# Kernel tuning notes

Hardware: AMD Instinct MI355X
Metric: run time of the kernel (lower is better)

## Reference

```python
"""Two layers of a hybrid diffusion / flow-matching backbone over latent tokens with a context prefix.

Each layer: adaLN-modulated RMSNorm -> one combined input projection whose columns are split into
three parallel head groups (bidirectional RG-LRU, bidirectional Mamba-2 SSD, differential attention
with 2-D axial rotary) -> concatenation over head groups -> one output projection -> gated residual;
then adaLN-modulated RMSNorm -> SwiGLU FFN -> gated residual. Context tokens share all layer weights,
are modulated by c_ctx instead of c, and read only context tokens; latent tokens read context and
latent tokens. A final RMSNorm is applied to the latent stream.

Inputs:  x (BATCH, SEQ, D_MODEL), c (BATCH, D_MODEL), ctx (BATCH, CTX_LEN, D_MODEL), c_ctx (D_MODEL,),
         per-layer parameters stacked along a leading DEPTH axis.
Output:  (BATCH, SEQ, D_MODEL) latent stream.
"""
import math
import jax
import jax.numpy as jnp
from jax import lax
import numpy as np

D_MODEL = 1024
BATCH = 16
SEQ = 2048
DEPTH = 2

CTX_LEN = 256
GRID_W = 64
NORM_EPS = 1e-6

D_MIX = D_MODEL
RG_WIDTH = D_MIX // 4
SSD_WIDTH = D_MIX // 4
DA_WIDTH = D_MIX - RG_WIDTH - SSD_WIDTH

RG_HEADS = 4
RG_BLOCK = RG_WIDTH // RG_HEADS
RG_CONV = 4
RG_C = 8.0

SSD_HEADDIM = 64
SSD_HEADS = SSD_WIDTH // SSD_HEADDIM
SSD_GROUPS = 2
SSD_STATE = 64
SSD_CONV = 4
SSD_CHUNK = 128
SSD_XBC = SSD_WIDTH + 2 * SSD_GROUPS * SSD_STATE

DA_HEADS = 4
DA_HEAD_DIM = DA_WIDTH // (2 * DA_HEADS)
DA_V_DIM = 2 * DA_HEAD_DIM
ROPE_BASE = 10000.0
Q_BLOCK = 128

D_FF = ((8 * D_MODEL + 3 * 256 - 1) // (3 * 256)) * 256

IN_SIZES = (RG_WIDTH, RG_WIDTH, SSD_WIDTH, SSD_XBC, 2 * SSD_HEADS, DA_WIDTH, DA_WIDTH, DA_HEADS * DA_V_DIM)
D_IN = sum(IN_SIZES)
IN_OFFSETS = tuple(int(v) for v in np.cumsum(IN_SIZES)[:-1])


F32 = jnp.float32


def rmsnorm(x, g):
    xf = x.astype(F32)
    y = xf * lax.rsqrt(jnp.mean(xf * xf, axis=-1, keepdims=True) + NORM_EPS)
    return (y * g.astype(F32)).astype(x.dtype)


def modulate(x, shift, scale):
    return x * (1 + scale) + shift


def dwconv_centred(x, w, b):
    k = w.shape[0]
    y = lax.conv_general_dilated(x, w[:, None, :], window_strides=(1,),
                                 padding=[(k // 2, k - 1 - k // 2)],
                                 dimension_numbers=("NWC", "WIO", "NWC"),
                                 feature_group_count=x.shape[-1])
    return y + b


def swiglu(x, w_gate, w_up, w_down):
    return (jax.nn.silu(x @ w_gate) * (x @ w_up)) @ w_down


def blockdiag(x, w, b):
    xs = x.reshape(x.shape[:-1] + (RG_HEADS, RG_BLOCK))
    return jnp.einsum("blhi,hij->blhj", xs, w).reshape(x.shape) + b


def rglru_coeffs(xc, w_a, b_a, w_x, b_x, lam):
    r = jax.nn.sigmoid(blockdiag(xc, w_a, b_a).astype(F32))
    i = jax.nn.sigmoid(blockdiag(xc, w_x, b_x).astype(F32))
    log_a = -RG_C * r * jax.nn.softplus(-lam.astype(F32))
    a = jnp.exp(log_a)
    bx = jnp.sqrt(-jnp.expm1(2.0 * log_a)) * (i * xc.astype(F32))
    return a, bx


def linear_scan(a, bx, h0, reverse):
    def combine(left, right):
        a_l, b_l = left
        a_r, b_r = right
        return a_l * a_r, a_r * b_l + b_r
    a_cum, h = lax.associative_scan(combine, (a, bx), axis=1, reverse=reverse)
    return h + a_cum * h0[:, None, :]


def rglru_mixer(x_ctx, g_ctx, x_lat, g_lat, conv_w, conv_b, w_a, b_a, w_x, b_x, lam, need_ctx):
    xc_ctx = dwconv_centred(x_ctx, conv_w, conv_b)
    xc_lat = dwconv_centred(x_lat, conv_w, conv_b)
    h_ctx_sum = 0.0
    h_lat_sum = 0.0
    for direction, rev in enumerate((False, True)):
        a_c, b_c = rglru_coeffs(xc_ctx, w_a[direction], b_a[direction], w_x[direction], b_x[direction], lam[direction])
        h_c = linear_scan(a_c, b_c, jnp.zeros_like(b_c[:, 0]), rev)
        h_end = h_c[:, 0] if rev else h_c[:, -1]
        a_l, b_l = rglru_coeffs(xc_lat, w_a[direction], b_a[direction], w_x[direction], b_x[direction], lam[direction])
        h_lat_sum = h_lat_sum + linear_scan(a_l, b_l, h_end, rev)
        if need_ctx:
            h_ctx_sum = h_ctx_sum + h_c
    y_lat = (h_lat_sum * jax.nn.gelu(g_lat.astype(F32))).astype(x_lat.dtype)
    y_ctx = (h_ctx_sum * jax.nn.gelu(g_ctx.astype(F32))).astype(x_ctx.dtype) if need_ctx else None
    return y_ctx, y_lat


def segsum(a):
    t = a.shape[-1]
    a_rep = jnp.broadcast_to(a[..., :, None], a.shape + (t,))
    strict = jnp.tril(jnp.ones((t, t), dtype=bool), -1)
    cs = jnp.cumsum(jnp.where(strict, a_rep, 0.0), axis=-2)
    return jnp.where(jnp.tril(jnp.ones((t, t), dtype=bool)), cs, -jnp.inf)


def ssd_scan(x, dt, a_neg, bm, cm, h0):
    b, L, H, P = x.shape
    n_state = bm.shape[-1]
    nc = L // SSD_CHUNK
    xd = (x * dt[..., None]).reshape(b, nc, SSD_CHUNK, H, P)
    bc = bm.reshape(b, nc, SSD_CHUNK, H, n_state)
    cc = cm.reshape(b, nc, SSD_CHUNK, H, n_state)
    a_dt = (dt * a_neg).reshape(b, nc, SSD_CHUNK, H).transpose(0, 3, 1, 2)
    a_cs = jnp.cumsum(a_dt, axis=-1)
    decay = jnp.exp(segsum(a_dt))
    scores = jnp.einsum("bclhn,bcshn->bhcls", cc, bc) * decay
    y_diag = jnp.einsum("bhcls,bcshp->bclhp", scores, xd)
    decay_states = jnp.exp(a_cs[..., -1:] - a_cs)
    states = jnp.einsum("bclhn,bhcl,bclhp->bchpn", bc, decay_states, xd)
    states = jnp.concatenate([h0[:, None], states], axis=1)
    chunk_a = jnp.pad(a_cs[..., -1], ((0, 0), (0, 0), (1, 0)))
    decay_chunk = jnp.exp(segsum(chunk_a))
    new_states = jnp.einsum("bhzc,bchpn->bzhpn", decay_chunk, states)
    entry_states, final_state = new_states[:, :-1], new_states[:, -1]
    y_off = jnp.einsum("bclhn,bchpn,bhcl->bclhp", cc, entry_states, jnp.exp(a_cs))
    return (y_diag + y_off).reshape(b, L, H, P), final_state


def gated_group_rmsnorm(y, z, g):
    b, n = z.shape[:2]
    v = y.reshape(b, n, SSD_WIDTH) * jax.nn.silu(z.astype(F32))
    v = v.reshape(b, n, SSD_GROUPS, SSD_WIDTH // SSD_GROUPS)
    v = v * lax.rsqrt(jnp.mean(v * v, axis=-1, keepdims=True) + NORM_EPS)
    return (v.reshape(b, n, SSD_WIDTH) * g.astype(F32)).astype(z.dtype)


def ssd_mixer(z_ctx, xbc_ctx, dt_ctx, z_lat, xbc_lat, dt_lat, conv_w, conv_b, dt_bias, a_log, d_skip, norm_g, need_ctx):
    def prep(xbc, dt_raw):
        xbc = jax.nn.silu(dwconv_centred(xbc, conv_w, conv_b)).astype(F32)
        b, n = xbc.shape[:2]
        xs, bm, cm = jnp.split(xbc, (SSD_WIDTH, SSD_WIDTH + SSD_GROUPS * SSD_STATE), axis=-1)
        xs = xs.reshape(b, n, SSD_HEADS, SSD_HEADDIM)
        rep = SSD_HEADS // SSD_GROUPS
        bm = jnp.repeat(bm.reshape(b, n, SSD_GROUPS, SSD_STATE), rep, axis=2)
        cm = jnp.repeat(cm.reshape(b, n, SSD_GROUPS, SSD_STATE), rep, axis=2)
        dts = jax.nn.softplus(dt_raw.astype(F32).reshape(b, n, 2, SSD_HEADS) + dt_bias.astype(F32))
        return xs, bm, cm, dts

    xs_c, b_c, c_c, dt_c = prep(xbc_ctx, dt_ctx)
    xs_l, b_l, c_l, dt_l = prep(xbc_lat, dt_lat)
    dsk = d_skip.astype(F32)[:, None]
    y_c = xs_c * dsk
    y_l = xs_l * dsk
    bsz = xs_c.shape[0]
    for direction in range(2):
        if direction == 0:
            flip = lambda t: t
        else:
            flip = lambda t: jnp.flip(t, axis=1)
        a_neg = -jnp.exp(a_log[direction].astype(F32))
        h0 = jnp.zeros((bsz, SSD_HEADS, SSD_HEADDIM, SSD_STATE), F32)
        yc_dir, h_ctx_end = ssd_scan(flip(xs_c), flip(dt_c[:, :, direction]), a_neg, flip(b_c), flip(c_c), h0)
        yl_dir, _ = ssd_scan(flip(xs_l), flip(dt_l[:, :, direction]), a_neg, flip(b_l), flip(c_l), h_ctx_end)
        y_l = y_l + flip(yl_dir)
        if need_ctx:
            y_c = y_c + flip(yc_dir)
    out_l = gated_group_rmsnorm(y_l, z_lat, norm_g)
    out_c = gated_group_rmsnorm(y_c, z_ctx, norm_g) if need_ctx else None
    return out_c, out_l


def axial_rope_tables(row, col):
    half = DA_HEAD_DIM // 2
    inv_freq = jnp.power(ROPE_BASE, -jnp.arange(0, half, 2, dtype=F32) / half)
    ang_r = row.astype(F32)[:, None] * inv_freq
    ang_c = col.astype(F32)[:, None] * inv_freq
    return jnp.cos(ang_r), jnp.sin(ang_r), jnp.cos(ang_c), jnp.sin(ang_c)


def rotate(x, cos, sin):
    x1, x2 = jnp.split(x, 2, axis=-1)
    return jnp.concatenate([x1 * cos - x2 * sin, x1 * sin + x2 * cos], axis=-1)


def apply_axial_rope(x, rope):
    cos_r, sin_r, cos_c, sin_c = (t[:, None, None, :] for t in rope)
    xf = x.astype(F32)
    half = DA_HEAD_DIM // 2
    out = jnp.concatenate([rotate(xf[..., :half], cos_r, sin_r), rotate(xf[..., half:], cos_c, sin_c)], axis=-1)
    return out.astype(x.dtype)


def diff_attn_core(q, k, v, lam):
    s = jnp.einsum("bqhcd,bkhcd->bhcqk", q, k).astype(F32)
    p = jax.nn.softmax(s, axis=-1)
    w = (p[:, :, 0] - lam * p[:, :, 1]).astype(v.dtype)
    return jnp.einsum("bhqk,bkhd->bqhd", w, v)


def diff_attn_mixer(q_ctx, k_ctx, v_ctx, q_lat, k_lat, v_lat, rope, lam_vec, subln_g, layer_idx, need_ctx):
    b, n = q_lat.shape[:2]
    m = q_ctx.shape[1]
    scale = DA_HEAD_DIM ** -0.5
    kc = k_ctx.reshape(b, m, DA_HEADS, 2, DA_HEAD_DIM)
    vc = v_ctx.reshape(b, m, DA_HEADS, DA_V_DIM)
    ql = apply_axial_rope(q_lat.reshape(b, n, DA_HEADS, 2, DA_HEAD_DIM), rope) * scale
    kl = apply_axial_rope(k_lat.reshape(b, n, DA_HEADS, 2, DA_HEAD_DIM), rope)
    vl = v_lat.reshape(b, n, DA_HEADS, DA_V_DIM)
    lam_init = 0.8 - 0.6 * math.exp(-0.3 * layer_idx)
    lv = lam_vec.astype(F32)
    lam = jnp.exp(jnp.sum(lv[0] * lv[1])) - jnp.exp(jnp.sum(lv[2] * lv[3])) + lam_init
    k_all = jnp.concatenate([kl, kc], axis=1)
    v_all = jnp.concatenate([vl, vc], axis=1)
    nb = n // Q_BLOCK
    q_blocks = ql.reshape(b, nb, Q_BLOCK, DA_HEADS, 2, DA_HEAD_DIM).swapaxes(0, 1)
    o_blocks = lax.map(lambda qb: diff_attn_core(qb, k_all, v_all, lam), q_blocks)
    o_lat = o_blocks.swapaxes(0, 1).reshape(b, n, DA_HEADS, DA_V_DIM)

    def finish(o):
        return (rmsnorm(o, subln_g) * (1.0 - lam_init)).reshape(o.shape[0], o.shape[1], DA_WIDTH)

    y_lat = finish(o_lat)
    if need_ctx:
        qc = q_ctx.reshape(b, m, DA_HEADS, 2, DA_HEAD_DIM) * scale
        y_ctx = finish(diff_attn_core(qc, kc, vc, lam))
    else:
        y_ctx = None
    return y_ctx, y_lat


def hybrid_layer(h_ctx, h_lat, mod_ctx, mod_lat, rope, layer_idx, need_ctx,
                 norm1_g, w_in, rg_conv_w, rg_conv_b, rg_w_a, rg_b_a, rg_w_x, rg_b_x, rg_lambda,
                 ssd_conv_w, ssd_conv_b, ssd_dt_bias, ssd_a_log, ssd_d, ssd_norm_g,
                 da_lambda, da_subln_g, w_out, norm2_g, w_gate, w_up, w_down):
    csh1, csc1, cg1, csh2, csc2, cg2 = mod_ctx
    sh1, sc1, g1, sh2, sc2, g2 = mod_lat
    u_ctx = modulate(rmsnorm(h_ctx, norm1_g), csh1, csc1) @ w_in
    u_lat = modulate(rmsnorm(h_lat, norm1_g), sh1, sc1) @ w_in
    rgx_c, rgg_c, sz_c, sxbc_c, sdt_c, q_c, k_c, v_c = jnp.split(u_ctx, IN_OFFSETS, axis=-1)
    rgx_l, rgg_l, sz_l, sxbc_l, sdt_l, q_l, k_l, v_l = jnp.split(u_lat, IN_OFFSETS, axis=-1)

    rg_c, rg_l = rglru_mixer(rgx_c, rgg_c, rgx_l, rgg_l, rg_conv_w, rg_conv_b,
                             rg_w_a, rg_b_a, rg_w_x, rg_b_x, rg_lambda, need_ctx)
    ssd_c, ssd_l = ssd_mixer(sz_c, sxbc_c, sdt_c, sz_l, sxbc_l, sdt_l, ssd_conv_w, ssd_conv_b,
                             ssd_dt_bias, ssd_a_log, ssd_d, ssd_norm_g, need_ctx)
    da_c, da_l = diff_attn_mixer(q_c, k_c, v_c, q_l, k_l, v_l, rope, da_lambda, da_subln_g,
                                 layer_idx, need_ctx)

    mix_lat = jnp.concatenate([rg_l, ssd_l, da_l], axis=-1) @ w_out
    h_lat = h_lat + g1 * mix_lat
    h_lat = h_lat + g2 * swiglu(modulate(rmsnorm(h_lat, norm2_g), sh2, sc2), w_gate, w_up, w_down)
    if need_ctx:
        mix_ctx = jnp.concatenate([rg_c, ssd_c, da_c], axis=-1) @ w_out
        h_ctx = h_ctx + cg1 * mix_ctx
        h_ctx = h_ctx + cg2 * swiglu(modulate(rmsnorm(h_ctx, norm2_g), csh2, csc2), w_gate, w_up, w_down)
    return h_ctx, h_lat


def setup_inputs(seed: int = 0) -> dict:
    key = jax.random.key(seed)
    ks = iter(jax.random.split(key, 48))

    def nrm(shape, scale):
        return jax.random.normal(next(ks), shape, F32) * scale

    def gain(shape):
        return 1.0 + nrm(shape, 0.02)

    a0 = jax.random.uniform(next(ks), (DEPTH, 2, RG_WIDTH), F32, 0.9, 0.999)
    s0 = a0 ** (1.0 / RG_C)
    rg_lambda = jnp.log(s0) - jnp.log1p(-s0)
    dt0 = jnp.exp(jax.random.uniform(next(ks), (DEPTH, 2, SSD_HEADS), F32, math.log(1e-3), math.log(1e-1)))
    ssd_dt_bias = dt0 + jnp.log(-jnp.expm1(-dt0))
    ssd_a_log = jnp.log(jax.random.uniform(next(ks), (DEPTH, 2, SSD_HEADS), F32, 1.0, 16.0))

    return {
        "x": nrm((BATCH, SEQ, D_MODEL), 1.0),
        "c": nrm((BATCH, D_MODEL), 1.0),
        "ctx": nrm((BATCH, CTX_LEN, D_MODEL), 1.0),
        "c_ctx": nrm((D_MODEL,), 1.0),
        "w_mod": nrm((DEPTH, D_MODEL, 6 * D_MODEL), 0.3 * D_MODEL ** -0.5),
        "b_mod": nrm((DEPTH, 6 * D_MODEL), 0.02),
        "norm1_g": gain((DEPTH, D_MODEL)),
        "w_in": nrm((DEPTH, D_MODEL, D_IN), D_MODEL ** -0.5),
        "rg_conv_w": nrm((DEPTH, RG_CONV, RG_WIDTH), RG_CONV ** -0.5),
        "rg_conv_b": nrm((DEPTH, RG_WIDTH), 0.02),
        "rg_w_a": nrm((DEPTH, 2, RG_HEADS, RG_BLOCK, RG_BLOCK), RG_BLOCK ** -0.5),
        "rg_b_a": nrm((DEPTH, 2, RG_WIDTH), 0.02),
        "rg_w_x": nrm((DEPTH, 2, RG_HEADS, RG_BLOCK, RG_BLOCK), RG_BLOCK ** -0.5),
        "rg_b_x": nrm((DEPTH, 2, RG_WIDTH), 0.02),
        "rg_lambda": rg_lambda,
        "ssd_conv_w": nrm((DEPTH, SSD_CONV, SSD_XBC), SSD_CONV ** -0.5),
        "ssd_conv_b": nrm((DEPTH, SSD_XBC), 0.02),
        "ssd_dt_bias": ssd_dt_bias,
        "ssd_a_log": ssd_a_log,
        "ssd_d": gain((DEPTH, SSD_HEADS)),
        "ssd_norm_g": gain((DEPTH, SSD_WIDTH)),
        "da_lambda": nrm((DEPTH, 4, DA_HEAD_DIM), 0.1),
        "da_subln_g": gain((DEPTH, DA_V_DIM)),
        "w_out": nrm((DEPTH, D_MIX, D_MODEL), D_MIX ** -0.5),
        "norm2_g": gain((DEPTH, D_MODEL)),
        "w_gate": nrm((DEPTH, D_MODEL, D_FF), D_MODEL ** -0.5),
        "w_up": nrm((DEPTH, D_MODEL, D_FF), D_MODEL ** -0.5),
        "w_down": nrm((DEPTH, D_FF, D_MODEL), D_FF ** -0.5),
        "final_norm_g": gain((D_MODEL,)),
    }


def reference(x, c, ctx, c_ctx, w_mod, b_mod, norm1_g, w_in, rg_conv_w, rg_conv_b, rg_w_a, rg_b_a,
              rg_w_x, rg_b_x, rg_lambda, ssd_conv_w, ssd_conv_b, ssd_dt_bias, ssd_a_log, ssd_d,
              ssd_norm_g, da_lambda, da_subln_g, w_out, norm2_g, w_gate, w_up, w_down, final_norm_g):
    n = x.shape[1]
    rows = n // GRID_W
    row = jnp.repeat(jnp.arange(rows, dtype=jnp.int32), GRID_W)
    col = jnp.tile(jnp.arange(GRID_W, dtype=jnp.int32), rows)
    rope = axial_rope_tables(row, col)
    h_lat, h_ctx = x, ctx
    for l in range(DEPTH):
        need_ctx = l < DEPTH - 1
        mod_lat = jnp.split((jax.nn.silu(c) @ w_mod[l] + b_mod[l])[:, None, :], 6, axis=-1)
        mod_ctx = jnp.split(jax.nn.silu(c_ctx) @ w_mod[l] + b_mod[l], 6, axis=-1)
        h_ctx, h_lat = hybrid_layer(
            h_ctx, h_lat, mod_ctx, mod_lat, rope, l, need_ctx,
            norm1_g[l], w_in[l], rg_conv_w[l], rg_conv_b[l], rg_w_a[l], rg_b_a[l], rg_w_x[l], rg_b_x[l],
            rg_lambda[l], ssd_conv_w[l], ssd_conv_b[l], ssd_dt_bias[l], ssd_a_log[l], ssd_d[l],
            ssd_norm_g[l], da_lambda[l], da_subln_g[l], w_out[l], norm2_g[l], w_gate[l], w_up[l], w_down[l])
    return rmsnorm(h_lat, final_norm_g)
```

## Files before the change

kernel.hip:

```cpp
#include <hip/hip_runtime.h>
#include <hip/hip_cooperative_groups.h>
#include <cstdio>
#include <cstdint>
namespace cg = cooperative_groups;

#define LAS __attribute__((address_space(3)))
#define DI __device__ __forceinline__
typedef unsigned short bf16_t;
typedef short bf16x8 __attribute__((ext_vector_type(8)));
typedef short s16x4 __attribute__((ext_vector_type(4)));
typedef float f32x4 __attribute__((ext_vector_type(4)));
typedef float f32x2 __attribute__((ext_vector_type(2)));
typedef float f32x16 __attribute__((ext_vector_type(16)));
typedef unsigned u32x4 __attribute__((ext_vector_type(4)));
typedef unsigned u32x2 __attribute__((ext_vector_type(2)));

constexpr int DM = 1024, NB = 16, SEQ = 2048, CTXL = 256;
constexpr int M_LAT = NB * SEQ, M_CTX = NB * CTXL, M_ALL = M_LAT + M_CTX;
constexpr int NU = 2816, DFF = 2816, NGU = 5632, DIN = 2824;
constexpr int C_RGX = 0, C_RGG = 256, C_SZ = 512, C_XBC = 768, C_Q = 1280, C_K = 1792, C_V = 2304;
constexpr float EPS = 1e-6f;
constexpr float QSCALE = 0.125f * 1.4426950408889634f;
enum { I_X = 0, I_C, I_CTX, I_CCTX, I_WMOD, I_BMOD, I_N1G, I_WIN, I_RGCW, I_RGCB, I_RGWA, I_RGBA, I_RGWX, I_RGBX, I_RGLAM, I_SCW, I_SCB, I_SDTB, I_SALOG,
       I_SD, I_SNG, I_DALAM, I_DASG, I_WOUT, I_N2G, I_WGATE, I_WUP, I_WDOWN, I_FNG, N_IN };

constexpr size_t MiB = 1u << 20;
constexpr size_t WS_MOD = 1 * MiB;
constexpr size_t WS_BIAS_IN = 2 * MiB;
constexpr size_t WS_BIAS_DT = 2 * MiB + 512 * 1024;
constexpr size_t WS_BIAS_GU = 3 * MiB;
constexpr size_t WS_ROPE = 4 * MiB;
constexpr size_t WS_WDT = 4 * MiB + 64 * 1024;
constexpr size_t WS_DT = 5 * MiB;
constexpr size_t WS_ROWPART = 8 * MiB;
constexpr size_t ROWPART_STRIDE = (size_t)M_ALL * 16;
constexpr size_t WS_W = 20 * MiB;
constexpr size_t W_LAYER = 24 * MiB, W_IN = 0, W_OUT = 5 * MiB + 512 * 1024, W_GU = 7 * MiB + 512 * 1024, W_DOWN = 18 * MiB + 512 * 1024;
constexpr size_t WS_CS = 68 * MiB;
constexpr size_t WS_DTS = 70 * MiB;
constexpr size_t WS_HCTX = 426 * MiB;
constexpr size_t WS_HB = 84 * MiB;
constexpr size_t WS_U = 156 * MiB;
constexpr size_t WS_MIX = 354 * MiB;
constexpr size_t WS_RGS = 426 * MiB;
constexpr size_t WS_XBCA = 444 * MiB;
constexpr size_t WS_XC = 480 * MiB;
constexpr size_t WS_END = 498 * MiB;
constexpr int LDS_BYTES = 147456;
constexpr int REP_P0 = 1, REP_P1 = 1, REP_P2 = 1, REP_P4 = 1; constexpr bool P2_SKIP_SSD_ON_REP = false, P2_SKIP_ATT_ON_REP = false, P2_SKIP_RG_ON_REP = false;

struct Args { const float* in[N_IN]; float* out; unsigned char* ws; };
typedef const unsigned char __attribute__((address_space(4)))* kptr_t;
struct KA {
    kptr_t kb;
    __device__ __forceinline__ const float* in(int i) const { return *(const float* const __attribute__((address_space(4)))*)(kb + 8 * i); }
    __device__ __forceinline__ float* out() const { return *(float* const __attribute__((address_space(4)))*)(kb + 8 * N_IN); }
    __device__ __forceinline__ unsigned char* ws() const { return *(unsigned char* const __attribute__((address_space(4)))*)(kb + 8 * (N_IN + 1)); }
};
__device__ __forceinline__ KA ka_fresh() { kptr_t p = (kptr_t)__builtin_amdgcn_kernarg_segment_ptr(); asm volatile("" : "+s"(p)); return KA{p}; }

DI unsigned cvt_pk_bf16(float lo, float hi) { unsigned r; asm volatile("v_cvt_pk_bf16_f32 %0, %1, %2" : "=v"(r) : "v"(lo), "v"(hi)); return r; }
DI unsigned f2bf(float f) { unsigned u = __builtin_bit_cast(unsigned, f); return (u + 0x7fffu + ((u >> 16) & 1u)) >> 16; }
DI float bf2f(unsigned v) { return __builtin_bit_cast(float, v << 16); }
DI float bflo(unsigned w) { return __builtin_bit_cast(float, w << 16); }
DI float bfhi(unsigned w) { return __builtin_bit_cast(float, w & 0xffff0000u); }
DI float sigmoidf_(float x) { return 1.0f / (1.0f + __expf(-x)); }
DI float siluf_(float x) { return x / (1.0f + __expf(-x)); }
DI float log1p_small(float e) { return e < 1e-3f ? e * (1.0f - 0.5f * e) : __logf(1.0f + e); }
DI float softplusf_(float x) { return fmaxf(x, 0.f) + log1p_small(__expf(-fabsf(x))); }
DI float neg_expm1(float x) { return x > -0.02f ? -x * (1.0f + x * (0.5f + x * 0.16666667f)) : 1.0f - __expf(x); }
DI float gelu_tanh(float x) { const float u = 0.7978845608028654f * (x + 0.044715f * x * x * x); return x / (1.0f + __expf(-2.0f * u)); }
DI float uniformf(float v) { return __builtin_bit_cast(float, __builtin_amdgcn_readfirstlane(__builtin_bit_cast(int, v))); }
DI float wave_sum(float v) {
#pragma unroll
    for (int o = 1; o < 64; o <<= 1) v += __shfl_xor(v, o);
    return v;
}
DI int crow(int r, int hi) { return (r & 3) + 8 * (r >> 2) + 4 * hi; }
#define LDS_WAIT() asm volatile("s_waitcnt lgkmcnt(0)" ::: "memory")
DI int lane_fresh() { int r; asm volatile("v_mbcnt_lo_u32_b32 %0, -1, 0\n\tv_mbcnt_hi_u32_b32 %0, -1, %0" : "=v"(r)); return r; }
DI int launder_s(int x) { asm volatile("" : "+s"(x)); return x; }
DI int launder(int x) { asm volatile("" : "+v"(x)); return x; }

namespace pg8 {
#define PG8_LAS __attribute__((address_space(3)))
constexpr int BM = 256, BK = 64, HALF = 128, HTB = HALF * BK * 2, STAGE_BYTES = 8 * HTB, NXCD = 8, WGM = 8;
__host__ __device__ __forceinline__ int lds_byte(int r, int c) { const int st = (r >> 4) * 2 + (c >> 5), rr = r & 15, cc = c & 31, ob = rr * 64 + cc * 2; return st * 1024 + (ob ^ (((ob >> 9) & 1) << 5)); }
__host__ __device__ __forceinline__ void stage_rc(int b, int& R, int& C) { const int st = b / 1024, sb = b % 1024, swz = sb ^ (((sb >> 9) & 1) << 5); R = (st >> 1) * 16 + swz / 64; C = (st & 1) * 32 + (swz % 64) / 2; }
__host__ __device__ __forceinline__ int perm32(int rho) { const int n = rho >> 4, i = rho & 15; return 8 * (i >> 2) + 4 * n + (i & 3); }
struct Unit { int pm, pn; };
struct Gemm { const bf16_t* A; const bf16_t* Bt; int K; };

struct TileOrder {
    int nM, nN, nwg, G, c, n2;
    __device__ void init(int nM_, int nN_, int G_, int c_, int n2_) { nM = nM_; nN = nN_; nwg = nM * nN; G = G_; c = c_; n2 = n2_; }
    __device__ bool next(int i, Unit& u) const {
        const int L = i * G + c;
        if (L < nwg) {
            int wgid = L; { const int q = nwg / NXCD, r = nwg % NXCD, xcd = wgid % NXCD, off = wgid / NXCD; wgid = (xcd < r ? xcd * (q + 1) : r * (q + 1) + (xcd - r) * q) + off; }
            const int nig = WGM * nN, gid = wgid / nig, fm = gid * WGM, gsz = (nM - fm) < WGM ? (nM - fm) : WGM;
            u.pm = fm + ((wgid % nig) % gsz); u.pn = (wgid % nig) / gsz; return true;
        }
        const int L2 = L - nwg;
        if (L2 < n2) { u.pm = 128 + (L2 & 15); const int ci = L2 >> 4; u.pn = ci == 0 ? 0 : (ci < 3 ? ci + 2 : ci + 4); return true; }
        return false;
    }
};

template <class Epi, bool ALIGN_EPI>
__device__ __forceinline__ void gemm_phase(PG8_LAS unsigned char* lds, const Gemm g, const TileOrder& S, const Epi& E, const int wave_id) {
    const int lane = lane_fresh(), wid = launder_s(wave_id), tid = wid * 64 + lane, wr = wid >> 2, wc = wid & 3, fr = lane & 15, fq = lane >> 4;
    const int K = g.K, nt = K / BK;
    unsigned voffA[2], voffB[2];
#pragma unroll
    for (int i = 0; i < 2; ++i) { int R, C; stage_rc(tid * 16 + i * 8192, R, C); const int Rb = (R & ~31) + perm32(R & 31);
        voffA[i] = (unsigned)(R * K + C) * 2u; voffB[i] = (unsigned)(Rb * K + C) * 2u; }
    const size_t kstep = (size_t)(BK * 2);
    const size_t hstep = (size_t)HALF * K * 2;
    const size_t tstep = 2 * hstep;
    const unsigned ldsw = (unsigned)wid * 1024u;
    const int aoff = lds_byte(wr * 64 + fr, fq * 8), boff = lds_byte(wc * 32 + fr, fq * 8);
#define PG8_SA(b, h) (((b) * 2 + (h)) * HTB)
#define PG8_SB(b, h) ((4 + (b) * 2 + (h)) * HTB)
#define PG8_STAGE(bufoff, gbase, voff) do { _Pragma("unroll") for (int _i = 0; _i < 2; ++_i) \
        __builtin_amdgcn_global_load_lds((const unsigned*)((const char*)(gbase) + (voff)[_i]), (PG8_LAS unsigned*)(lds + (bufoff) + ldsw + _i * 8192), 16, 0, 0); } while (0)
#define PG8_LDA(dst, b, h) do { _Pragma("unroll") for (int m = 0; m < 4; ++m) _Pragma("unroll") for (int k = 0; k < 2; ++k) dst[m][k] = *(const PG8_LAS bf16x8*)(lds + PG8_SA(b, h) + aoff + m * 2048 + k * 1024); } while (0)
#define PG8_LDB(dst, b, h) do { _Pragma("unroll") for (int n = 0; n < 2; ++n) _Pragma("unroll") for (int k = 0; k < 2; ++k) dst[n][k] = *(const PG8_LAS bf16x8*)(lds + PG8_SB(b, h) + boff + n * 2048 + k * 1024); } while (0)
#define PG8_MMA(ai, bj, At, Bt) do { __builtin_amdgcn_s_setprio(1); _Pragma("unroll") for (int m = 0; m < 4; ++m) _Pragma("unroll") for (int n = 0; n < 2; ++n) _Pragma("unroll") for (int k = 0; k < 2; ++k) \
        acc[ai][bj][m][n] = __builtin_amdgcn_mfma_f32_16x16x32_bf16(Bt[n][k], At[m][k], acc[ai][bj][m][n], 0, 0, 0); __builtin_amdgcn_s_setprio(0); } while (0)
#define PG8_WAIT_V(n) asm volatile("s_waitcnt vmcnt(" #n ")" ::: "memory")
#define PG8_WAIT_L(n) asm volatile("s_waitcnt lgkmcnt(" #n ")" ::: "memory")
#define PG8_BAR __builtin_amdgcn_s_barrier()
#define PG8_SCHED __builtin_amdgcn_sched_barrier(0)
    Unit cur, nxt; int ui = 0;
    if (!S.next(0, cur)) return;
    f32x4 acc[2][2][4][2];
#pragma unroll
    for (int a = 0; a < 2; ++a)
#pragma unroll
        for (int b = 0; b < 2; ++b)
#pragma unroll
            for (int m = 0; m < 4; ++m)
#pragma unroll
                for (int n = 0; n < 2; ++n) acc[a][b][m][n] = (f32x4){0.f, 0.f, 0.f, 0.f};
    bf16x8 At[4][2], B0[2][2], B1[2][2];
    const char* cA = (const char*)g.A + (size_t)cur.pm * tstep; const char* cB = (const char*)g.Bt + (size_t)cur.pn * tstep;
    PG8_STAGE(PG8_SB(0, 0), cB, voffB); PG8_STAGE(PG8_SB(0, 1), cB + hstep, voffB); PG8_STAGE(PG8_SA(0, 0), cA, voffA); PG8_STAGE(PG8_SA(0, 1), cA + hstep, voffA);
    if (wr == 1) PG8_BAR;
    PG8_WAIT_V(2); PG8_BAR;
    PG8_STAGE(PG8_SB(1, 0), cB + kstep, voffB); PG8_STAGE(PG8_SA(1, 0), cA + kstep, voffA); PG8_STAGE(PG8_SB(1, 1), cB + hstep + kstep, voffB);
    PG8_WAIT_V(6); PG8_BAR;
    for (;;) {
        const bool has_next = S.next(ui + 1, nxt);
        const char* nA = has_next ? (const char*)g.A + (size_t)nxt.pm * tstep : cA; const char* nB = has_next ? (const char*)g.Bt + (size_t)nxt.pn * tstep : cB;
        for (int t = 0; t < nt; t += 2) {
            const bool last = (t == nt - 2);
            const char* a1 = cA + (size_t)(t + 1) * kstep;
            const char* a2 = last ? nA : cA + (size_t)(t + 2) * kstep; const char* b2 = last ? nB : cB + (size_t)(t + 2) * kstep;
            const char* a3 = a2 + kstep; const char* b3 = b2 + kstep;
            PG8_LDB(B0, 0, 0); PG8_LDB(B1, 0, 1); PG8_SCHED; PG8_LDA(At, 0, 0); PG8_STAGE(PG8_SA(1, 1), a1 + hstep, voffA);
            PG8_WAIT_V(8); PG8_WAIT_L(0); PG8_BAR; PG8_MMA(0, 0, At, B0); PG8_MMA(0, 1, At, B1); PG8_BAR; PG8_SCHED;
            PG8_LDA(At, 0, 1); PG8_STAGE(PG8_SB(0, 0), b2, voffB); PG8_STAGE(PG8_SB(0, 1), b2 + hstep, voffB); PG8_STAGE(PG8_SA(0, 0), a2, voffA);
            PG8_WAIT_V(8); PG8_WAIT_L(0); PG8_BAR; PG8_MMA(1, 0, At, B0); PG8_MMA(1, 1, At, B1); PG8_BAR; PG8_SCHED;
            PG8_LDB(B0, 1, 0); PG8_LDB(B1, 1, 1); PG8_SCHED; PG8_LDA(At, 1, 0); PG8_STAGE(PG8_SA(0, 1), a2 + hstep, voffA);
            PG8_WAIT_V(8); PG8_WAIT_L(0); PG8_BAR; PG8_MMA(0, 0, At, B0); PG8_MMA(0, 1, At, B1); PG8_BAR; PG8_SCHED;
            PG8_LDA(At, 1, 1); PG8_STAGE(PG8_SB(1, 0), b3, voffB); PG8_STAGE(PG8_SB(1, 1), b3 + hstep, voffB); PG8_STAGE(PG8_SA(1, 0), a3, voffA);
            PG8_WAIT_V(8); PG8_WAIT_L(0); PG8_BAR; PG8_MMA(1, 0, At, B0); PG8_MMA(1, 1, At, B1); PG8_BAR; PG8_SCHED;
        }
        if constexpr (ALIGN_EPI) { if (wr == 0) PG8_BAR; }
        E(acc, cur, wr, wc, fr, fq);
        if (!has_next) break;
#pragma unroll
        for (int a = 0; a < 2; ++a)
#pragma unroll
            for (int b = 0; b < 2; ++b)
#pragma unroll
                for (int m = 0; m < 4; ++m)
#pragma unroll
                    for (int n = 0; n < 2; ++n) acc[a][b][m][n] = (f32x4){0.f, 0.f, 0.f, 0.f};
        cur = nxt; cA = nA; cB = nB; ++ui;
        if constexpr (ALIGN_EPI) { if (wr == 1) PG8_BAR; }
    }
    PG8_WAIT_V(0);
    if constexpr (!ALIGN_EPI) { if (wr == 0) PG8_BAR; }
    PG8_BAR;
#undef PG8_SA
#undef PG8_SB
#undef PG8_STAGE
#undef PG8_LDA
#undef PG8_LDB
#undef PG8_MMA
#undef PG8_WAIT_V
#undef PG8_WAIT_L
#undef PG8_BAR
#undef PG8_SCHED
}

DI float row_rstd(const float* rowpart, int row) {
    const f32x4* rp = (const f32x4*)(rowpart + (size_t)row * 16);
    const f32x4 a = rp[0], b = rp[1], c = rp[2], d = rp[3];
    const float s = ((a.x + a.y) + (a.z + a.w)) + ((b.x + b.y) + (b.z + b.w)) + ((c.x + c.y) + (c.z + c.w)) + ((d.x + d.y) + (d.z + d.w));
    return 1.0f / sqrtf(s * (1.0f / DM) + EPS);
}

struct EpiIn {
    bf16_t* U; const float* rowpart; const float* bias; const float* rope;
    __device__ __forceinline__ void operator()(const f32x4 (&acc)[2][2][4][2], const Unit& u, int wr, int wc, int fr, int fq) const {
        const bool isctx = u.pm >= 128; const int bidx = isctx ? 16 : (u.pm >> 3);
        const int kind = (u.pn == 5 || u.pn == 6) ? 1 : ((u.pn == 7 || u.pn == 8) ? 2 : 0);
        const bool dorope = (kind != 0) && !isctx;
        const float osc = (kind == 1) ? QSCALE : 1.0f;
        const int colb = u.pn * BM + wc * 32 + 8 * fq;
        const float* bp = bias + (size_t)bidx * NU + colb;
        f32x4 bv[2][2];
#pragma unroll
        for (int bj = 0; bj < 2; ++bj)
#pragma unroll
            for (int n = 0; n < 2; ++n) bv[bj][n] = *(const f32x4*)(bp + bj * HALF + 4 * n);
#pragma unroll
        for (int ai = 0; ai < 2; ++ai)
#pragma unroll
            for (int m = 0; m < 4; ++m) {
                const int row = u.pm * BM + ai * HALF + wr * 64 + m * 16 + fr;
                const float rstd = row_rstd(rowpart, row);
                f32x4 cs[4];
                if (dorope) { const int t = row & (SEQ - 1); const int pos = (wc & 1) ? (t & 63) : (t >> 6);
                    const f32x4* rp = (const f32x4*)(rope + (size_t)(pos * 16 + 8 * (fq & 1)) * 2);
                    cs[0] = rp[0]; cs[1] = rp[1]; cs[2] = rp[2]; cs[3] = rp[3]; }
                bf16_t* rowp = U + (size_t)row * NU + colb;
#pragma unroll
                for (int bj = 0; bj < 2; ++bj) {
                    f32x4 v0 = acc[ai][bj][m][0] * rstd + bv[bj][0], v1 = acc[ai][bj][m][1] * rstd + bv[bj][1];
                    if (kind != 0) {
                        float x[8] = {v0[0], v0[1], v0[2], v0[3], v1[0], v1[1], v1[2], v1[3]};
#pragma unroll
                        for (int i = 0; i < 8; ++i) {
                            const float p = __shfl_xor(x[i], 32);
                            if (dorope) { const float co = cs[i >> 1][(i & 1) * 2], si = cs[i >> 1][(i & 1) * 2 + 1];
                                x[i] = (fq < 2) ? (x[i] * co - p * si) : (p * si + x[i] * co); }
                            x[i] *= osc;
                        }
                        v0 = (f32x4){x[0], x[1], x[2], x[3]}; v1 = (f32x4){x[4], x[5], x[6], x[7]};
                    }
                    u32x4 w; w.x = cvt_pk_bf16(v0[0], v0[1]); w.y = cvt_pk_bf16(v0[2], v0[3]); w.z = cvt_pk_bf16(v1[0], v1[1]); w.w = cvt_pk_bf16(v1[2], v1[3]);
                    *(u32x4*)(rowp + bj * HALF) = w;
                }
                asm volatile("" ::: "memory");
            }
    }
};

struct EpiRes {
    const float* hin_lat; const float* hin_ctx; float* hout_lat; float* hout_ctx;
    const float* gate;
    bf16_t* HBo; const float* gnext; const float* scnext;
    float* rowpart;
    __device__ __forceinline__ void operator()(const f32x4 (&acc)[2][2][4][2], const Unit& u, int wr, int wc, int fr, int fq) const {
        const bool isctx = u.pm >= 128; const int bidx = isctx ? 16 : (u.pm >> 3);
        const int colb = u.pn * BM + wc * 32 + 8 * fq;
        f32x4 gv[2][2], gm[2][2];
#pragma unroll
        for (int bj = 0; bj < 2; ++bj)
#pragma unroll
            for (int n = 0; n < 2; ++n) {
                gv[bj][n] = *(const f32x4*)(gate + (size_t)bidx * 6144 + colb + bj * HALF + 4 * n);
                if (HBo) { const f32x4 g = *(const f32x4*)(gnext + colb + bj * HALF + 4 * n), s = *(const f32x4*)(scnext + (size_t)bidx * 6144 + colb + bj * HALF + 4 * n); gm[bj][n] = g * (s + 1.0f); }
                else gm[bj][n] = (f32x4){0.f, 0.f, 0.f, 0.f};
            }
#pragma unroll
        for (int ai = 0; ai < 2; ++ai)
#pragma unroll
            for (int m = 0; m < 4; ++m) {
                const int row = u.pm * BM + ai * HALF + wr * 64 + m * 16 + fr;
                const float* hi_ = isctx ? hin_ctx + (size_t)(row - M_LAT) * DM : hin_lat + (size_t)row * DM;
                float* ho_ = isctx ? hout_ctx + (size_t)(row - M_LAT) * DM : hout_lat + (size_t)row * DM;
                float ss = 0.f;
#pragma unroll
                for (int bj = 0; bj < 2; ++bj) {
                    const int col = colb + bj * HALF;
                    const f32x4 h0 = *(const f32x4*)(hi_ + col), h1 = *(const f32x4*)(hi_ + col + 4);
                    const f32x4 n0 = h0 + gv[bj][0] * acc[ai][bj][m][0], n1 = h1 + gv[bj][1] * acc[ai][bj][m][1];
                    *(f32x4*)(ho_ + col) = n0; *(f32x4*)(ho_ + col + 4) = n1;
                    ss += (n0[0] * n0[0] + n0[1] * n0[1]) + (n0[2] * n0[2] + n0[3] * n0[3]) + (n1[0] * n1[0] + n1[1] * n1[1]) + (n1[2] * n1[2] + n1[3] * n1[3]);
                    if (HBo) { const f32x4 p0 = n0 * gm[bj][0], p1 = n1 * gm[bj][1];
                        u32x4 w; w.x = cvt_pk_bf16(p0[0], p0[1]); w.y = cvt_pk_bf16(p0[2], p0[3]); w.z = cvt_pk_bf16(p1[0], p1[1]); w.w = cvt_pk_bf16(p1[2], p1[3]);
                        *(u32x4*)(HBo + (size_t)row * DM + col) = w; }
                }
                ss += __shfl_xor(ss, 16); ss += __shfl_xor(ss, 32);
                if (fq == 0) rowpart[(size_t)row * 16 + u.pn * 4 + wc] = ss;
                asm volatile("" ::: "memory");
            }
    }
};

struct EpiGLU {
    bf16_t* HID; const float* rowpart; const float* bias;
    __device__ __forceinline__ void operator()(const f32x4 (&acc)[2][2][4][2], const Unit& u, int wr, int wc, int fr, int fq) const {
        const bool isctx = u.pm >= 128; const int bidx = isctx ? 16 : (u.pm >> 3);
        const float* bp = bias + (size_t)bidx * NGU + u.pn * BM + wc * 32 + 8 * fq;
        f32x4 bv[2][2];
#pragma unroll
        for (int bj = 0; bj < 2; ++bj)
#pragma unroll
            for (int n = 0; n < 2; ++n) bv[bj][n] = *(const f32x4*)(bp + bj * HALF + 4 * n);
#pragma unroll
        for (int ai = 0; ai < 2; ++ai)
#pragma unroll
            for (int m = 0; m < 4; ++m) {
                const int row = u.pm * BM + ai * HALF + wr * 64 + m * 16 + fr;
                const float rstd = row_rstd(rowpart, row);
                float o[8];
#pragma unroll
                for (int n = 0; n < 2; ++n) { const f32x4 g = acc[ai][0][m][n] * rstd + bv[0][n], uu = acc[ai][1][m][n] * rstd + bv[1][n];
#pragma unroll
                    for (int e = 0; e < 4; ++e) o[4 * n + e] = siluf_(g[e]) * uu[e]; }
                u32x4 w; w.x = cvt_pk_bf16(o[0], o[1]); w.y = cvt_pk_bf16(o[2], o[3]); w.z = cvt_pk_bf16(o[4], o[5]); w.w = cvt_pk_bf16(o[6], o[7]);
                *(u32x4*)(HID + (size_t)row * DFF + u.pn * HALF + wc * 32 + 8 * fq) = w;
                asm volatile("" ::: "memory");
            }
    }
};
}

DI void transpose_item(const float* W, int ldw, int col0, bf16_t* WT, int K, int dstrow0, int k0, LAS float* scr, int lane) {
#pragma unroll 8
    for (int i = 0; i < 32; ++i) { const int kk = 2 * i + (lane >> 5); scr[kk * 33 + (lane & 31)] = W[(size_t)(k0 + kk) * ldw + col0 + (lane & 31)]; }
    LDS_WAIT();
    const int c = lane & 7;
#pragma unroll
    for (int j = 0; j < 4; ++j) { const int n = (lane >> 3) + 8 * j; const LAS float* s = scr + (8 * c) * 33 + n;
        u32x4 o; o.x = f2bf(s[0]) | (f2bf(s[33]) << 16); o.y = f2bf(s[2 * 33]) | (f2bf(s[3 * 33]) << 16); o.z = f2bf(s[4 * 33]) | (f2bf(s[5 * 33]) << 16); o.w = f2bf(s[6 * 33]) | (f2bf(s[7 * 33]) << 16);
        *(u32x4*)(WT + (size_t)(dstrow0 + n) * K + k0 + 8 * c) = o; }
    LDS_WAIT();
}

DI void gemv17(LAS float* A, LAS float* red, const float* W, int ldw, int col0, int ncols, float* out, int ldo, int oc0, const float* addv, int tid) {
    const int col = tid & 63, ks = tid >> 6;
    float acc[17];
#pragma unroll
    for (int b = 0; b < 17; ++b) acc[b] = 0.f;
    const float* wp = W + (size_t)(ks * 128) * ldw + col0 + (col < ncols ? col : 0);
    for (int k4 = 0; k4 < 32; ++k4) {
        const float w0 = wp[0], w1 = wp[ldw], w2 = wp[2 * (size_t)ldw], w3 = wp[3 * (size_t)ldw]; wp += 4 * (size_t)ldw;
#pragma unroll
        for (int b = 0; b < 17; ++b) { const f32x4 a = *(const LAS f32x4*)(A + b * 1024 + ks * 128 + k4 * 4); acc[b] += (a.x * w0 + a.y * w1) + (a.z * w2 + a.w * w3); }
    }
#pragma unroll
    for (int b = 0; b < 17; ++b) red[(ks * 17 + b) * 64 + col] = acc[b];
    __syncthreads();
    for (int o = tid; o < 17 * 64; o += 512) { const int b = o >> 6, cc = o & 63;
        if (cc < ncols) { float s = 0.f;
#pragma unroll
            for (int k = 0; k < 8; ++k) s += red[(k * 17 + b) * 64 + cc];
            if (addv) s += addv[cc];
            out[(size_t)b * ldo + oc0 + cc] = s; } }
    __syncthreads();
}

DI int swz128(int row, int piece) { return row * 128 + ((piece ^ ((row >> 1) & 7)) << 4); }
DI int tr64_st(int k, int c) { const int kk = (k & ~0xC) | ((k & 4) << 1) | ((k & 8) >> 1); return ((kk >> 3) * 2 + (c >> 5)) * 512 + ((kk & 7) * 32 + (c & 31)) * 2; }
DI int tr_rd_base(int lane) { return ((lane & 3) << 3) | (((lane >> 2) & 3) << 6) | (((lane >> 4) & 1) << 5) | (((lane >> 5) & 1) << 8); }
template <int OFF> DI s16x4 tr_read_g(int vb) { s16x4 r; asm volatile("ds_read_b64_tr_b16 %0, %1 offset:%2" : "=&v"(r) : "v"(vb), "i"(OFF) : "memory"); return r; }
#define PKV(L, H) (bf16x8){L[0], L[1], L[2], L[3], H[0], H[1], H[2], H[3]}
#define PK4G(P, BASE, OUT) do { unsigned a0 = cvt_pk_bf16(P[BASE + 0], P[BASE + 1]), a1 = cvt_pk_bf16(P[BASE + 2], P[BASE + 3]);   \
    unsigned b0 = cvt_pk_bf16(P[BASE + 4], P[BASE + 5]), b1 = cvt_pk_bf16(P[BASE + 6], P[BASE + 7]);                              \
    auto r0 = __builtin_amdgcn_permlane32_swap(a0, b0, false, false); auto r1 = __builtin_amdgcn_permlane32_swap(a1, b1, false, false); \
    u32x4 w = {r0[0], r1[0], r0[1], r1[1]}; OUT = __builtin_bit_cast(bf16x8, w); } while (0)

DI void rg_unit(const KA a, LAS unsigned char* lds, int l, int b, int hd, int half, int tid_in) {
    const int tid_u = launder(tid_in);
    const int lane_u = tid_u & 63, wid = __builtin_amdgcn_readfirstlane(tid_u >> 6);
    LAS unsigned char* XCT = lds;
    LAS float* AA = (LAS float*)(lds + 32768);
    LAS float* BX = (LAS float*)(lds + 65536);
    LAS bf16_t* GT = (LAS bf16_t*)(lds + 98304);
    LAS bf16_t* RT = (LAS bf16_t*)(lds + 114688);
    LAS float* SUB = (LAS float*)(lds + 131072);
    LAS float* START = SUB + 1024;
    LAS float* CARRY = START + 512;
    unsigned char* ws = a.ws();
    const bf16_t* U = (const bf16_t*)(ws + WS_U); const bf16_t* XC = (const bf16_t*)(ws + WS_XC); bf16_t* RGS = (bf16_t*)(ws + WS_RGS); bf16_t* MIX = (bf16_t*)(ws + WS_MIX);
    const int chb = hd * 64 + 32 * half;
    for (int dir = 0; dir < 2; ++dir) {
        const int cj = 32 * half + (lane_u & 31), hi0 = lane_u >> 5;
        const float* wa = a.in(I_RGWA) + (size_t)((l * 2 + dir) * 4 + hd) * 4096;
        const float* wx = a.in(I_RGWX) + (size_t)((l * 2 + dir) * 4 + hd) * 4096;
        bf16x8 wfa[4], wfx[4];
#pragma unroll
        for (int ks = 0; ks < 4; ++ks) {
            u32x4 pa, px;
#pragma unroll
            for (int jj = 0; jj < 4; ++jj) { const int i0 = 16 * ks + 8 * hi0 + 2 * jj;
                pa[jj] = f2bf(wa[i0 * 64 + cj]) | (f2bf(wa[(i0 + 1) * 64 + cj]) << 16);
                px[jj] = f2bf(wx[i0 * 64 + cj]) | (f2bf(wx[(i0 + 1) * 64 + cj]) << 16); }
            wfa[ks] = __builtin_bit_cast(bf16x8, pa); wfx[ks] = __builtin_bit_cast(bf16x8, px);
        }
        const float ba = a.in(I_RGBA)[(size_t)(l * 2 + dir) * 256 + hd * 64 + cj], bxb = a.in(I_RGBX)[(size_t)(l * 2 + dir) * 256 + hd * 64 + cj];
        const float sp8 = -8.0f * softplusf_(-a.in(I_RGLAM)[(size_t)(l * 2 + dir) * 256 + hd * 64 + cj]);
        if (tid_u < 32) CARRY[tid_u] = 0.f;
#define RG_ROWBASE(blk) ((blk) == 0 ? M_LAT + b * CTXL : b * SEQ + (dir ? 8 - (blk) : (blk) - 1) * 256)
#define RG_DMA_XC(blk) do { const int rb_ = RG_ROWBASE(blk); _Pragma("unroll") for (int k_ = 0; k_ < 4; ++k_) { const int row_ = 8 * (4 * wid + k_) + (lane >> 3), pc_ = (lane & 7) ^ ((row_ >> 1) & 7); \
            __builtin_amdgcn_global_load_lds((const unsigned*)(XC + (size_t)(rb_ + row_) * 256 + hd * 64 + 8 * pc_), (LAS unsigned*)(XCT + (4 * wid + k_) * 1024), 16, 0, 0); } } while (0)
        { const int lane = lane_u; RG_DMA_XC(0); }
        for (int blk = 0; blk < 9; ++blk) {
            const int lane = launder(lane_u), r32 = lane & 31, hi = lane >> 5, tid = wid * 64 + lane, c = tid & 31, s = tid >> 5;
            const int rowbase = RG_ROWBASE(blk);
            const bool need = (blk != 0) || (l == 0);
            asm volatile("s_waitcnt vmcnt(0)" ::: "memory"); __syncthreads();
            if (dir == 1 && need) {
#pragma unroll
                for (int k = 0; k < 2; ++k) { const int row = 16 * (2 * wid + k) + (lane >> 2), pc = lane & 3;
                    __builtin_amdgcn_global_load_lds((const unsigned*)(U + (size_t)(rowbase + row) * NU + C_RGG + chb + 8 * pc), (LAS unsigned*)((LAS unsigned char*)GT + (2 * wid + k) * 1024), 16, 0, 0);
                    __builtin_amdgcn_global_load_lds((const unsigned*)(RGS + (size_t)(rowbase + row) * 256 + chb + 8 * pc), (LAS unsigned*)((LAS unsigned char*)RT + (2 * wid + k) * 1024), 16, 0, 0); }
            }
            { f32x16 za = {}, zx = {}; const int row = 32 * wid + r32;
#pragma unroll
              for (int ks = 0; ks < 4; ++ks) { const bf16x8 af = *(const LAS bf16x8*)(XCT + swz128(row, 2 * ks + hi));
                  za = __builtin_amdgcn_mfma_f32_32x32x16_bf16(af, wfa[ks], za, 0, 0, 0); zx = __builtin_amdgcn_mfma_f32_32x32x16_bf16(af, wfx[ks], zx, 0, 0, 0); }
#pragma unroll
              for (int i = 0; i < 16; ++i) { const int tt = 32 * wid + crow(i, hi);
                  const float xcv = bf2f(*(const LAS bf16_t*)(XCT + swz128(tt, cj >> 3) + (cj & 7) * 2));
                  const float r = sigmoidf_(za[i] + ba), ig = sigmoidf_(zx[i] + bxb);
                  const float la = sp8 * r;
                  AA[tt * 32 + r32] = __expf(la); BX[tt * 32 + r32] = sqrtf(neg_expm1(2.0f * la)) * (ig * xcv); } }
            __syncthreads();
            if (blk + 1 < 9) RG_DMA_XC(blk + 1);
            { float Ap = 1.f, Hh = 0.f;
#pragma unroll
              for (int k = 0; k < 16; ++k) { const int tt = 16 * s + (dir ? 15 - k : k); const float av = AA[tt * 32 + c], bv = BX[tt * 32 + c]; Hh = av * Hh + bv; Ap *= av; }
              SUB[(s * 32 + c) * 2] = Ap; SUB[(s * 32 + c) * 2 + 1] = Hh; }
            __syncthreads();
            if (tid < 32) { float carry = CARRY[tid];
#pragma unroll
                for (int si = 0; si < 16; ++si) { const int s2 = dir ? 15 - si : si; START[s2 * 32 + tid] = carry; carry = SUB[(s2 * 32 + tid) * 2] * carry + SUB[(s2 * 32 + tid) * 2 + 1]; }
                CARRY[tid] = carry; }
            if (blk + 1 < 9) asm volatile("s_waitcnt vmcnt(4)" ::: "memory"); else asm volatile("s_waitcnt vmcnt(0)" ::: "memory");
            __syncthreads();
            { float h = START[s * 32 + c];
#pragma unroll
              for (int k = 0; k < 16; ++k) { const int tt = 16 * s + (dir ? 15 - k : k); h = AA[tt * 32 + c] * h + BX[tt * 32 + c];
                  if (need) { const size_t row = (size_t)(rowbase + tt);
                      if (dir == 0) RGS[row * 256 + chb + c] = (bf16_t)f2bf(h);
                      else MIX[row * DM + chb + c] = (bf16_t)f2bf((bf2f(RT[tt * 32 + c]) + h) * gelu_tanh(bf2f(GT[tt * 32 + c]))); } } }
        }
        asm volatile("s_waitcnt vmcnt(0)" ::: "memory"); __syncthreads();
#undef RG_ROWBASE
#undef RG_DMA_XC
    }
}

DI void ssd_unit(const KA a, LAS unsigned char* lds, int l, int b, int head, int dir, int tid_in) {
    const int tid_u = launder(tid_in);
    const int lane_u = tid_u & 63, wid = __builtin_amdgcn_readfirstlane(tid_u >> 6);
    LAS unsigned char* BD = lds + 98304; LAS unsigned char* HL = lds + 114688;
    unsigned char* ws = a.ws();
    const bf16_t* XA = (const bf16_t*)(ws + WS_XBCA); const float* CS = (const float*)(ws + WS_CS); const float* DTS = (const float*)(ws + WS_DTS);
    float* YS = (float*)(ws + WS_HB) + (size_t)dir * M_ALL * 256;
    const int grp = head >> 1, j8 = dir * 4 + head;
    const int lb = wid >> 1, ph = wid & 1;
    const int pb = (wid >> 1) & 1, nb = wid & 1;
    f32x16 Hreg = {};
    for (int i = tid_u; i < 2048; i += 512) ((LAS unsigned*)HL)[i] = 0u;
#define SSD_CHUNK(c) ((c) < 2 ? 256 + b * 2 + (dir ? 1 - (c) : (c)) : b * 16 + (dir ? 17 - (c) : (c) - 2))
#define SSD_DMA(c, buf) do { const int ci_ = SSD_CHUNK(c); const int row0_ = 128 * ci_; LAS unsigned char* db_ = lds + (buf) * 49152; \
        _Pragma("unroll") for (int e_ = 0; e_ < 2; ++e_) { \
            { const int srow_ = 8 * (2 * wid + e_) + (lane >> 3), pc_ = (lane & 7) ^ ((srow_ >> 1) & 7); const int grow_ = dir ? row0_ + 127 - srow_ : row0_ + srow_; \
              const bf16_t* src_ = XA + (size_t)grow_ * 512 + 256 + grp * 64 + 8 * pc_; \
              __builtin_amdgcn_global_load_lds((const unsigned*)src_, (LAS unsigned*)(db_ + (2 * wid + e_) * 1024), 16, 0, 0); \
              __builtin_amdgcn_global_load_lds((const unsigned*)(src_ + 128), (LAS unsigned*)(db_ + 16384 + (2 * wid + e_) * 1024), 16, 0, 0); } \
            { const int kk_ = 8 * (2 * wid + e_) + ((lane & 31) >> 2), k_ = (kk_ & ~0xC) | ((kk_ & 4) << 1) | ((kk_ & 8) >> 1), col_ = (lane >> 5) * 32 + (lane & 3) * 8; \
              const int grow_ = dir ? row0_ + 127 - k_ : row0_ + k_; \
              __builtin_amdgcn_global_load_lds((const unsigned*)(XA + (size_t)grow_ * 512 + head * 64 + col_), (LAS unsigned*)(db_ + 32768 + (2 * wid + e_) * 1024), 16, 0, 0); } } \
        if (wid < 4) { const float* sp_ = (wid < 2 ? CS : DTS) + ((size_t)ci_ * 8 + j8) * 128 + 64 * (wid & 1) + lane; \
            __builtin_amdgcn_global_load_lds((const unsigned*)sp_, (LAS unsigned*)(lds + 122880 + (buf) * 1024 + (wid >> 1) * 512 + (wid & 1) * 256), 4, 0, 0); } } while (0)
    { const int lane = lane_u; SSD_DMA(0, 0); }
    for (int c = 0; c < 18; ++c) {
        const int lane = launder(lane_u), r32 = lane & 31, hi = lane >> 5, tid = wid * 64 + lane;
        const int buf = c & 1;
        asm volatile("s_waitcnt vmcnt(0)" ::: "memory"); __syncthreads();
        if (c + 1 < 18) SSD_DMA(c + 1, buf ^ 1);
        LAS unsigned char* BT = lds + buf * 49152; LAS unsigned char* CT = BT + 16384; LAS unsigned char* XT = BT + 32768;
        const LAS float* CSL = (const LAS float*)(lds + 122880 + buf * 1024); const LAS float* DTL = CSL + 128;
        const int row0 = 128 * SSD_CHUNK(c);
        const float cs_end = CSL[127];
#pragma unroll
        for (int e = 0; e < 2; ++e) { const int q = tid + 512 * e, sr = q >> 3, p8 = q & 7;
            const u32x4 x = *(const LAS u32x4*)(BT + swz128(sr, p8)); const float f = __expf(cs_end - CSL[sr]) * DTL[sr];
            u32x4 w;
#pragma unroll
            for (int t = 0; t < 4; ++t) w[t] = cvt_pk_bf16(bflo(x[t]) * f, bfhi(x[t]) * f);
            *(LAS u32x4*)(BD + tr64_st(sr, 8 * p8)) = w; }
        {
            f32x16 accy = {}, acco = {};
            const float cs_l = CSL[32 * lb + r32];
            const int xb = (int)(uintptr_t)XT + tr_rd_base(lane) + ph * 512;
            for (int sb = 0; sb <= lb; ++sb) {
                f32x16 g = {};
#pragma unroll
                for (int ks = 0; ks < 4; ++ks) { const bf16x8 bf = *(const LAS bf16x8*)(BT + swz128(32 * sb + r32, 2 * ks + hi)); const bf16x8 cf = *(const LAS bf16x8*)(CT + swz128(32 * lb + r32, 2 * ks + hi));
                    g = __builtin_amdgcn_mfma_f32_32x32x16_bf16(bf, cf, g, 0, 0, 0); }
#pragma unroll
                for (int r = 0; r < 16; ++r) { const int sl = crow(r, hi); const float f = __expf(cs_l - CSL[32 * sb + sl]) * DTL[32 * sb + sl];
                    g[r] = (sb < lb || sl <= r32) ? g[r] * f : 0.f; }
                bf16x8 pa0, pa1; PK4G(g, 0, pa0); PK4G(g, 8, pa1);
                const int xs = xb + sb * 4096;
                const s16x4 l0 = tr_read_g<0>(xs), h0 = tr_read_g<1024>(xs), l1 = tr_read_g<2048>(xs), h1 = tr_read_g<3072>(xs);
                asm volatile("s_waitcnt lgkmcnt(0)" ::: "memory"); __builtin_amdgcn_sched_barrier(0);
                accy = __builtin_amdgcn_mfma_f32_32x32x16_bf16(pa0, PKV(l0, h0), accy, 0, 0, 0);
                accy = __builtin_amdgcn_mfma_f32_32x32x16_bf16(pa1, PKV(l1, h1), accy, 0, 0, 0);
            }
#pragma unroll
            for (int ks = 0; ks < 4; ++ks) { const bf16x8 cf = *(const LAS bf16x8*)(CT + swz128(32 * lb + r32, 2 * ks + hi)); const bf16x8 hf = *(const LAS bf16x8*)(HL + swz128(32 * ph + r32, 2 * ks + hi));
                acco = __builtin_amdgcn_mfma_f32_32x32x16_bf16(cf, hf, acco, 0, 0, 0); }
            if (c >= 2 || l == 0) {
#pragma unroll
                for (int r = 0; r < 16; ++r) { const int ll = 32 * lb + crow(r, hi); const int grow = dir ? row0 + 127 - ll : row0 + ll;
                    YS[(size_t)grow * 256 + head * 64 + 32 * ph + r32] = accy[r] + __expf(CSL[ll]) * acco[r]; }
            }
        }
        __syncthreads();
        if (wid < 4) {
            f32x16 sacc = {};
            const int xa = (int)(uintptr_t)XT + tr_rd_base(lane) + pb * 512, xbd = (int)(uintptr_t)BD + tr_rd_base(lane) + nb * 512;
#pragma unroll
            for (int kq = 0; kq < 4; ++kq) {
                const s16x4 al0 = tr_read_g<0>(xa + kq * 4096), ah0 = tr_read_g<1024>(xa + kq * 4096), al1 = tr_read_g<2048>(xa + kq * 4096), ah1 = tr_read_g<3072>(xa + kq * 4096);
                const s16x4 bl0 = tr_read_g<0>(xbd + kq * 4096), bh0 = tr_read_g<1024>(xbd + kq * 4096), bl1 = tr_read_g<2048>(xbd + kq * 4096), bh1 = tr_read_g<3072>(xbd + kq * 4096);
                asm volatile("s_waitcnt lgkmcnt(0)" ::: "memory"); __builtin_amdgcn_sched_barrier(0);
                sacc = __builtin_amdgcn_mfma_f32_32x32x16_bf16(PKV(al0, ah0), PKV(bl0, bh0), sacc, 0, 0, 0);
                sacc = __builtin_amdgcn_mfma_f32_32x32x16_bf16(PKV(al1, ah1), PKV(bl1, bh1), sacc, 0, 0, 0);
            }
            const float e_end = __expf(cs_end); const int n = 32 * nb + r32;
#pragma unroll
            for (int r = 0; r < 16; ++r) { Hreg[r] = e_end * Hreg[r] + sacc[r]; const int p = 32 * pb + crow(r, hi);
                *(LAS bf16_t*)(HL + swz128(p, n >> 3) + (n & 7) * 2) = (bf16_t)f2bf(Hreg[r]); }
        }
    }
    asm volatile("s_waitcnt vmcnt(0)" ::: "memory"); __syncthreads();
#undef SSD_CHUNK
#undef SSD_DMA
}

DI void ssd_combine_row(const KA a, int l, int row, int lane) {
    unsigned char* ws = a.ws();
    const bf16_t* U = (const bf16_t*)(ws + WS_U); const bf16_t* XA = (const bf16_t*)(ws + WS_XBCA); const float* YS = (const float*)(ws + WS_HB); bf16_t* MIX = (bf16_t*)(ws + WS_MIX);
    const int ch = 4 * lane, head = lane >> 4;
    const u32x2 xx = *(const u32x2*)(XA + (size_t)row * 512 + ch);
    const float xv[4] = {bflo(xx[0]), bfhi(xx[0]), bflo(xx[1]), bfhi(xx[1])};
    const float dsk = a.in(I_SD)[l * 4 + head];
    const f32x4 yf = *(const f32x4*)(YS + (size_t)row * 256 + ch), yb = *(const f32x4*)(YS + (size_t)M_ALL * 256 + (size_t)row * 256 + ch);
    const u32x2 zz = *(const u32x2*)(U + (size_t)row * NU + C_SZ + ch);
    const float z[4] = {bflo(zz[0]), bfhi(zz[0]), bflo(zz[1]), bfhi(zz[1])};
    float o[4]; float ss = 0.f;
#pragma unroll
    for (int e = 0; e < 4; ++e) { const float y = xv[e] * dsk + yf[e] + yb[e]; o[e] = y * siluf_(z[e]); ss += o[e] * o[e]; }
#pragma unroll
    for (int sft = 1; sft < 32; sft <<= 1) ss += __shfl_xor(ss, sft);
    const float rs = 1.0f / sqrtf(ss * (1.0f / 128.0f) + EPS);
    const f32x4 g = *(const f32x4*)(a.in(I_SNG) + (size_t)l * 256 + ch);
    u32x2 w; w.x = cvt_pk_bf16(o[0] * rs * g[0], o[1] * rs * g[1]); w.y = cvt_pk_bf16(o[2] * rs * g[2], o[3] * rs * g[3]);
    *(u32x2*)(MIX + (size_t)row * DM + 256 + ch) = w;
}

DI void preconv_rows(const KA a, int l, int gw, int NGW, int lane) {
    unsigned char* ws = a.ws();
    const bf16_t* U = (const bf16_t*)(ws + WS_U); bf16_t* XA = (bf16_t*)(ws + WS_XBCA); bf16_t* XC = (bf16_t*)(ws + WS_XC);
    float ws8[4][8], bs8[8], wr4[4][4], br4[4];
#pragma unroll
    for (int j = 0; j < 4; ++j) { const f32x4 w0 = *(const f32x4*)(a.in(I_SCW) + (size_t)l * 2048 + j * 512 + 8 * lane), w1 = *(const f32x4*)(a.in(I_SCW) + (size_t)l * 2048 + j * 512 + 8 * lane + 4);
        const f32x4 r0 = *(const f32x4*)(a.in(I_RGCW) + (size_t)l * 1024 + j * 256 + 4 * lane);
#pragma unroll
        for (int e = 0; e < 4; ++e) { ws8[j][e] = w0[e]; ws8[j][4 + e] = w1[e]; wr4[j][e] = r0[e]; } }
    { const f32x4 b0 = *(const f32x4*)(a.in(I_SCB) + (size_t)l * 512 + 8 * lane), b1 = *(const f32x4*)(a.in(I_SCB) + (size_t)l * 512 + 8 * lane + 4), r0 = *(const f32x4*)(a.in(I_RGCB) + (size_t)l * 256 + 4 * lane);
#pragma unroll
      for (int e = 0; e < 4; ++e) { bs8[e] = b0[e]; bs8[4 + e] = b1[e]; br4[e] = r0[e]; } }
    for (int row = gw; row < M_ALL; row += NGW) {
        const bool isctx = row >= M_LAT; const int t = isctx ? (row - M_LAT) & (CTXL - 1) : row & (SEQ - 1); const int seglen = isctx ? CTXL : SEQ;
        float v[8], r[4];
#pragma unroll
        for (int e = 0; e < 8; ++e) v[e] = bs8[e];
#pragma unroll
        for (int e = 0; e < 4; ++e) r[e] = br4[e];
#pragma unroll
        for (int j = 0; j < 4; ++j) { const int ts = t + j - 2;
            if (ts >= 0 && ts < seglen) { const bf16_t* up = U + (size_t)(row + j - 2) * NU;
                const u32x4 x = *(const u32x4*)(up + C_XBC + 8 * lane); const u32x2 y = *(const u32x2*)(up + C_RGX + 4 * lane);
#pragma unroll
                for (int e = 0; e < 4; ++e) { v[2 * e] += ws8[j][2 * e] * bflo(x[e]); v[2 * e + 1] += ws8[j][2 * e + 1] * bfhi(x[e]); }
                r[0] += wr4[j][0] * bflo(y[0]); r[1] += wr4[j][1] * bfhi(y[0]); r[2] += wr4[j][2] * bflo(y[1]); r[3] += wr4[j][3] * bfhi(y[1]); } }
        u32x4 w;
#pragma unroll
        for (int e = 0; e < 4; ++e) w[e] = cvt_pk_bf16(siluf_(v[2 * e]), siluf_(v[2 * e + 1]));
        *(u32x4*)(XA + (size_t)row * 512 + 8 * lane) = w;
        u32x2 w2; w2.x = cvt_pk_bf16(r[0], r[1]); w2.y = cvt_pk_bf16(r[2], r[3]);
        *(u32x2*)(XC + (size_t)row * 256 + 4 * lane) = w2;
    }
}
DI void ssd_chunk_scan(const KA a, int l, int ci, int lane) {
    unsigned char* ws = a.ws();
    const float* DT = (const float*)(ws + WS_DT); float* CS = (float*)(ws + WS_CS); float* DTS = (float*)(ws + WS_DTS);
    const int row0 = 128 * ci;
    const f32x4 d00 = *(const f32x4*)(DT + (size_t)(row0 + 2 * lane) * 8), d01 = *(const f32x4*)(DT + (size_t)(row0 + 2 * lane) * 8 + 4);
    const f32x4 d10 = *(const f32x4*)(DT + (size_t)(row0 + 2 * lane + 1) * 8), d11 = *(const f32x4*)(DT + (size_t)(row0 + 2 * lane + 1) * 8 + 4);
    const float dt0[8] = {d00[0], d00[1], d00[2], d00[3], d01[0], d01[1], d01[2], d01[3]}, dt1[8] = {d10[0], d10[1], d10[2], d10[3], d11[0], d11[1], d11[2], d11[3]};
#pragma unroll
    for (int j = 0; j < 8; ++j) {
        const float an = -__expf(a.in(I_SALOG)[l * 8 + j]);
        const float a0 = dt0[j] * an, a1 = dt1[j] * an;
        float incl = a0 + a1;
#pragma unroll
        for (int d = 1; d < 64; d <<= 1) { const float o = __shfl_up(incl, d); if (lane >= d) incl += o; }
        const float excl = incl - (a0 + a1);
        float* cs = CS + ((size_t)ci * 8 + j) * 128; float* ds = DTS + ((size_t)ci * 8 + j) * 128;
        if (j < 4) { cs[2 * lane] = excl + a0; cs[2 * lane + 1] = incl; ds[2 * lane] = dt0[j]; ds[2 * lane + 1] = dt1[j]; }
        else { const float tot = __shfl(incl, 63);
            cs[127 - 2 * lane] = tot - excl; cs[126 - 2 * lane] = tot - excl - a0; ds[127 - 2 * lane] = dt0[j]; ds[126 - 2 * lane] = dt1[j]; }
    }
}

namespace att {
constexpr int SHM_V = 16384, SHM_K = 16384;
constexpr float THR = 8.0f;
#define KSWZ(row, colB) ((row) * 256 + ((colB) ^ (((row) & 7) << 4)))
#define SBAR() __builtin_amdgcn_sched_barrier(0)
DI int v_st(int k, int c) { const int kk = (k & ~0xC) | ((k & 4) << 1) | ((k & 8) >> 1); return ((kk >> 3) * 4 + (c >> 5)) * 512 + ((kk & 7) * 32 + (c & 31)) * 2; }
DI int v_rd_base(int lane) { return ((lane & 3) << 3) | (((lane >> 2) & 3) << 6) | (((lane >> 4) & 1) << 5) | (((lane >> 5) & 1) << 8); }
constexpr int v_rd_off(int d0, int ks, int half) { return d0 * 512 + ks * 4096 + half * 2048; }
template <int OFF> DI s16x4 tr_read(int vb) { s16x4 r; asm volatile("ds_read_b64_tr_b16 %0, %1 offset:%2" : "=&v"(r) : "v"(vb), "i"(OFF) : "memory"); return r; }

template <int C> DI void qkt(f32x16& p0, f32x16& p1, const LAS char* Ks, const LAS char* Qs, int r32, int hi) {
    p0 = f32x16{}; p1 = f32x16{};
#pragma unroll
    for (int d = 0; d < 4; ++d) { const int d0 = 4 * C + d; const int cb = (d0 * 16 + hi * 8) * 2;
        const bf16x8 b0 = *(const LAS bf16x8*)(Ks + KSWZ(r32, cb));
        const bf16x8 b1 = *(const LAS bf16x8*)(Ks + KSWZ(32 + r32, cb));
        const bf16x8 q = *(const LAS bf16x8*)(Qs + KSWZ(r32, cb));
        p0 = __builtin_amdgcn_mfma_f32_32x32x16_bf16(b0, q, p0, 0, 0, 0);
        p1 = __builtin_amdgcn_mfma_f32_32x32x16_bf16(b1, q, p1, 0, 0, 0); }
}
DI void softmax_tile(f32x16& p0, f32x16& p1, float& m_reg, float& l_reg, float& alpha, bf16x8& pa0, bf16x8& pa1, bf16x8& pa2, bf16x8& pa3) {
    float pmax = p0[0];
#pragma unroll
    for (int r = 1; r < 16; ++r) pmax = fmaxf(pmax, p0[r]);
#pragma unroll
    for (int r = 0; r < 16; ++r) pmax = fmaxf(pmax, p1[r]);
    { auto rr = __builtin_amdgcn_permlane32_swap(__float_as_uint(pmax), __float_as_uint(pmax), false, false); pmax = fmaxf(__uint_as_float(rr[0]), __uint_as_float(rr[1])); }
    if (__builtin_expect(__all(pmax - m_reg <= THR), 1)) { alpha = 1.f; }
    else { const float mn = fmaxf(m_reg, pmax); alpha = __builtin_amdgcn_exp2f(m_reg - mn); m_reg = mn; }
    float ps = 0.f;
#pragma unroll
    for (int r = 0; r < 16; ++r) { p0[r] = __builtin_amdgcn_exp2f(p0[r] - m_reg); ps += p0[r]; }
#pragma unroll
    for (int r = 0; r < 16; ++r) { p1[r] = __builtin_amdgcn_exp2f(p1[r] - m_reg); ps += p1[r]; }
    { auto rr = __builtin_amdgcn_permlane32_swap(__float_as_uint(ps), __float_as_uint(ps), false, false); ps = __uint_as_float(rr[0]) + __uint_as_float(rr[1]); }
    l_reg = l_reg * alpha + ps;
#define PK4(P, BASE, OUT) do { unsigned a0 = cvt_pk_bf16(P[BASE + 0], P[BASE + 1]), a1 = cvt_pk_bf16(P[BASE + 2], P[BASE + 3]);   \
    unsigned b0 = cvt_pk_bf16(P[BASE + 4], P[BASE + 5]), b1 = cvt_pk_bf16(P[BASE + 6], P[BASE + 7]);                              \
    auto r0 = __builtin_amdgcn_permlane32_swap(a0, b0, false, false); auto r1 = __builtin_amdgcn_permlane32_swap(a1, b1, false, false); \
    u32x4 w = {r0[0], r1[0], r0[1], r1[1]}; OUT = __builtin_bit_cast(bf16x8, w); } while (0)
    PK4(p0, 0, pa0); PK4(p0, 8, pa1); PK4(p1, 0, pa2); PK4(p1, 8, pa3);
#undef PK4
}
template <int D0> DI void pv_one(f32x16& oa, f32x16& ob, int vb, const bf16x8 (&pa)[4], const bf16x8 (&pb)[4]) {
    const s16x4 l0 = tr_read<v_rd_off(D0, 0, 0)>(vb), h0 = tr_read<v_rd_off(D0, 0, 1)>(vb), l1 = tr_read<v_rd_off(D0, 1, 0)>(vb), h1 = tr_read<v_rd_off(D0, 1, 1)>(vb);
    const s16x4 l2 = tr_read<v_rd_off(D0, 2, 0)>(vb), h2 = tr_read<v_rd_off(D0, 2, 1)>(vb), l3 = tr_read<v_rd_off(D0, 3, 0)>(vb), h3 = tr_read<v_rd_off(D0, 3, 1)>(vb);
    asm volatile("s_waitcnt lgkmcnt(0)" ::: "memory"); SBAR();
#define PK(L, H) (bf16x8){L[0], L[1], L[2], L[3], H[0], H[1], H[2], H[3]}
    const bf16x8 v0 = PK(l0, h0), v1 = PK(l1, h1), v2 = PK(l2, h2), v3 = PK(l3, h3);
    oa = __builtin_amdgcn_mfma_f32_32x32x16_bf16(pa[0], v0, oa, 0, 0, 0); ob = __builtin_amdgcn_mfma_f32_32x32x16_bf16(pb[0], v0, ob, 0, 0, 0);
    oa = __builtin_amdgcn_mfma_f32_32x32x16_bf16(pa[1], v1, oa, 0, 0, 0); ob = __builtin_amdgcn_mfma_f32_32x32x16_bf16(pb[1], v1, ob, 0, 0, 0);
    oa = __builtin_amdgcn_mfma_f32_32x32x16_bf16(pa[2], v2, oa, 0, 0, 0); ob = __builtin_amdgcn_mfma_f32_32x32x16_bf16(pb[2], v2, ob, 0, 0, 0);
    oa = __builtin_amdgcn_mfma_f32_32x32x16_bf16(pa[3], v3, oa, 0, 0, 0); ob = __builtin_amdgcn_mfma_f32_32x32x16_bf16(pb[3], v3, ob, 0, 0, 0);
#undef PK
}

DI void attn_unit(LAS unsigned char* lds, const bf16_t* __restrict__ U, bf16_t* __restrict__ MIX, int qrow0, int lat0, int nlat, int ctx0, int nctx, int h,
                  float lam, float outscale, const float* __restrict__ subg, int tid_in) {
    const int tid = launder(tid_in);
    const int wid = __builtin_amdgcn_readfirstlane(tid >> 6), lane = tid & 63, r32 = lane & 31, hi = lane >> 5;
    LAS char* V_lds = (LAS char*)lds; LAS char* K_lds = (LAS char*)lds + 2 * SHM_V;
    LAS float* wsf = (LAS float*)(lds + 2 * SHM_V + 2 * SHM_K) + wid * 128;
    LAS char* Qs = (LAS char*)lds + 2 * SHM_V + 2 * SHM_K + 4096 + wid * 8192;
    float mA = -1e30f, lA = 0.f, mB = -1e30f, lB = 0.f;
    f32x16 oA[4] = {}, oB[4] = {};
    { const bf16_t* Qw = U + (size_t)(qrow0 + wid * 32 + r32) * NU + C_Q + h * 128 + hi * 8;
#pragma unroll
      for (int d0 = 0; d0 < 8; ++d0) *(LAS bf16x8*)(Qs + KSWZ(r32, (d0 * 16 + hi * 8) * 2)) = *(const bf16x8*)(Qw + d0 * 16); }
    const int vb0 = (int)(uintptr_t)V_lds + v_rd_base(lane);
    const int NT = nlat + nctx;
    unsigned offK[2], offV[2];
#pragma unroll
    for (int e = 0; e < 2; ++e) { const int row = 8 * wid + 4 * e + (lane >> 4), p = (lane & 15) ^ (row & 7); offK[e] = (unsigned)(row * NU + p * 8) * 2u;
        const int kk = 8 * wid + ((lane & 31) >> 2), k = (kk & ~0xC) | ((kk & 4) << 1) | ((kk & 8) >> 1), col = (2 * e + (lane >> 5)) * 32 + (lane & 3) * 8; offV[e] = (unsigned)(k * NU + col) * 2u; }
    const char* Ubase = (const char*)U + (size_t)h * 256;
#define KROW(j) ((j) < nlat ? lat0 + 64 * (j) : ctx0 + 64 * ((j) - nlat))
#define DMA_TILE(j, bsel) do { const char* tb_ = Ubase + (size_t)KROW(j) * (NU * 2); \
        _Pragma("unroll") for (int e_ = 0; e_ < 2; ++e_) { \
            __builtin_amdgcn_global_load_lds((const unsigned*)(tb_ + C_K * 2 + offK[e_]), (LAS unsigned*)(K_lds + (bsel) * SHM_K + (2 * wid + e_) * 1024), 16, 0, 0); \
            __builtin_amdgcn_global_load_lds((const unsigned*)(tb_ + C_V * 2 + offV[e_]), (LAS unsigned*)(V_lds + (bsel) * SHM_V + (2 * wid + e_) * 1024), 16, 0, 0); } } while (0)
    DMA_TILE(0, 0);
    asm volatile("s_waitcnt vmcnt(0)" ::: "memory"); __syncthreads();
    for (int j = 0; j < NT; ++j) {
        const int bsel = j & 1;
        if (j + 1 < NT) DMA_TILE(j + 1, bsel ^ 1);
        const LAS char* Ks = K_lds + bsel * SHM_K;
        f32x16 p0, p1; bf16x8 pa[4], pb[4]; float alA, alB;
        qkt<0>(p0, p1, Ks, Qs, r32, hi); softmax_tile(p0, p1, mA, lA, alA, pa[0], pa[1], pa[2], pa[3]);
        qkt<1>(p0, p1, Ks, Qs, r32, hi); softmax_tile(p0, p1, mB, lB, alB, pb[0], pb[1], pb[2], pb[3]);
        if (__any(alA < 1.f || alB < 1.f)) {
            if (hi == 0) { wsf[r32] = alA; wsf[32 + r32] = alB; }
            LDS_WAIT();
#pragma unroll
            for (int r = 0; r < 16; ++r) { const float fa = wsf[crow(r, hi)], fb = wsf[32 + crow(r, hi)];
#pragma unroll
                for (int d = 0; d < 4; ++d) { oA[d][r] *= fa; oB[d][r] *= fb; } }
        }
        const int vb = vb0 + bsel * SHM_V;
        pv_one<0>(oA[0], oB[0], vb, pa, pb); pv_one<1>(oA[1], oB[1], vb, pa, pb); pv_one<2>(oA[2], oB[2], vb, pa, pb); pv_one<3>(oA[3], oB[3], vb, pa, pb);
        asm volatile("s_waitcnt vmcnt(0)" ::: "memory"); __syncthreads();
    }
#undef KROW
#undef DMA_TILE
    if (hi == 0) { wsf[64 + r32] = lA; wsf[96 + r32] = lB; }
    LDS_WAIT();
    float ssq[16];
#pragma unroll
    for (int r = 0; r < 16; ++r) { const float ra = __builtin_amdgcn_rcpf(wsf[64 + crow(r, hi)]), rb = lam * __builtin_amdgcn_rcpf(wsf[96 + crow(r, hi)]);
        float s = 0.f;
#pragma unroll
        for (int d = 0; d < 4; ++d) { const float o = oA[d][r] * ra - oB[d][r] * rb; oA[d][r] = o; s += o * o; }
        ssq[r] = s; }
#pragma unroll
    for (int r = 0; r < 16; ++r) {
#pragma unroll
        for (int s = 1; s < 32; s <<= 1) ssq[r] += __shfl_xor(ssq[r], s);
    }
    float gsub[4];
#pragma unroll
    for (int d = 0; d < 4; ++d) gsub[d] = subg[32 * d + r32] * outscale;
#pragma unroll
    for (int r = 0; r < 16; ++r) { const float rs = 1.0f / sqrtf(ssq[r] * (1.0f / 128.0f) + EPS);
        bf16_t* op = MIX + (size_t)(qrow0 + wid * 32 + crow(r, hi)) * DM + 512 + h * 128 + r32;
#pragma unroll
        for (int d = 0; d < 4; ++d) op[32 * d] = (bf16_t)f2bf(oA[d][r] * rs * gsub[d]); }
    __syncthreads();
}
#undef KSWZ
#undef SBAR
}

#define XB_TMO      128
#define XB_XCNT(j)  (256  + 64 * (j))
#define XB_XSUB(j)  (1280 + 64 * (j))
#define XB_XGEN(j)  (2304 + 64 * (j))
#define XB_TOP      3328
#define XB_TOPGEN   3392
#define XCD_BAR_WORDS 3456
#define XB_SPIN_CAP (1u << 20)
DI unsigned xb_ld(unsigned* p)              { return __hip_atomic_load(p, __ATOMIC_RELAXED, __HIP_MEMORY_SCOPE_AGENT); }
DI unsigned xb_add(unsigned* p, unsigned v) { return __hip_atomic_fetch_add(p, v, __ATOMIC_RELAXED, __HIP_MEMORY_SCOPE_AGENT); }
DI unsigned xb_xcc_id() { return (unsigned)__builtin_amdgcn_s_getreg((3 << 11) | 20) & 0xFu; }
#define XB_SPIN(cond, bar) do { unsigned _sp = 0; while (cond) { __builtin_amdgcn_s_sleep(1); \
    if ((++_sp & 255u) == 0u) { if (xb_ld(&(bar)[XB_TMO])) break; if (_sp > XB_SPIN_CAP) { atomicAdd(&(bar)[XB_TMO], 1u); break; } } } } while (0)
struct XcdBarrier { unsigned* bar; unsigned x; volatile LAS unsigned* st; };
DI void xcd_barrier_complete(unsigned* bar, unsigned x, unsigned& nloc, unsigned& nx) {
    const unsigned G = gridDim.x;
    unsigned sum, cnt, mine, sp = 0u;
    for (;;) {
        sum = 0u; cnt = 0u; mine = 0u;
#pragma unroll
        for (unsigned j = 0; j < 16; ++j) { const unsigned c = xb_ld(&bar[XB_XCNT(j)]); sum += c; cnt += (c > 0u) ? 1u : 0u; mine = (j == x) ? c : mine; }
        if (sum == G) break;
        __builtin_amdgcn_s_sleep(1);
        if ((++sp & 255u) == 0u) { if (xb_ld(&bar[XB_TMO])) break; if (sp > XB_SPIN_CAP) { atomicAdd(&bar[XB_TMO], 1u); break; } }
    }
    nloc = mine > 0u ? mine : 1u; nx = cnt > 0u ? cnt : 1u;
}
DI void xcd_barrier(const XcdBarrier& b, int tid) {
    asm volatile("s_waitcnt vmcnt(0)" ::: "memory");
    __syncthreads();
    if (tid == 0) {
        unsigned* bar = b.bar;
        __builtin_amdgcn_s_waitcnt(0);
        unsigned nloc = b.st[0], nx = b.st[1];
        if (nloc == 0u) { xcd_barrier_complete(bar, b.x, nloc, nx); b.st[0] = nloc; b.st[1] = nx; }
        const unsigned old = xb_add(&bar[XB_XSUB(b.x)], 1u);
        const unsigned gen = old / nloc;
        if (old + 1u == (gen + 1u) * nloc) {
            __builtin_amdgcn_fence(__ATOMIC_RELEASE, "agent");
            asm volatile("s_waitcnt vmcnt(0)" ::: "memory");
            const unsigned og = xb_add(&bar[XB_TOP], 1u);
            const unsigned tg = og / nx;
            if (og + 1u == (tg + 1u) * nx) xb_add(&bar[XB_TOPGEN], 1u);
            else XB_SPIN(xb_ld(&bar[XB_TOPGEN]) == tg, bar);
            __builtin_amdgcn_fence(__ATOMIC_ACQUIRE, "agent");
            xb_add(&bar[XB_XGEN(b.x)], 1u);
            asm volatile("s_waitcnt vmcnt(0)" ::: "memory");
        } else {
            XB_SPIN(xb_ld(&bar[XB_XGEN(b.x)]) == gen, bar);
            __builtin_amdgcn_fence(__ATOMIC_ACQUIRE, "agent");
            asm volatile("s_waitcnt vmcnt(0)" ::: "memory");
        }
    }
    __syncthreads();
}

__global__ void __launch_bounds__(512) hybrid_fwd(Args args_unused) {
    extern __shared__ __attribute__((aligned(16))) unsigned char lds_raw[];
    LAS unsigned char* lds = (LAS unsigned char*)lds_raw;
    const int wave0 = __builtin_amdgcn_readfirstlane((int)threadIdx.x >> 6);
    const int G = gridDim.x, bid = blockIdx.x;
    const int vcu = (G % 8 == 0) ? (bid % 8) * (G / 8) + bid / 8 : bid;
    const int NGW = G * 8;
#define PHASE_IDS() const KA a = ka_fresh(); unsigned char* const ws = a.ws(); const int lane = lane_fresh(), wave = launder_s(wave0), tid = wave * 64 + lane, gw = vcu * 8 + wave; (void)tid; (void)gw; (void)ws
    {
        const KA a = ka_fresh(); unsigned* bar = (unsigned*)a.ws(); const unsigned x = (unsigned)__builtin_amdgcn_readfirstlane((int)xb_xcc_id());
        volatile LAS unsigned* st = (volatile LAS unsigned*)(lds + 143360);
        if (threadIdx.x == 0) { st[0] = 0u; st[1] = 0u; (void)xb_add(&bar[XB_XCNT(x)], 1u); }
        __syncthreads();
    }
#define GRID_BAR() do { const KA a_ = ka_fresh(); XcdBarrier xb_; xb_.bar = (unsigned*)a_.ws(); xb_.x = (unsigned)__builtin_amdgcn_readfirstlane((int)xb_xcc_id()); xb_.st = (volatile LAS unsigned*)(lds + 143360); \
        xcd_barrier(xb_, launder_s(wave0) * 64 + lane_fresh()); } while (0)

    {
        PHASE_IDS();
        float* MOD = (float*)(ws + WS_MOD); float* ROPE = (float*)(ws + WS_ROPE); float* WDT = (float*)(ws + WS_WDT);
        LAS float* A = (LAS float*)lds; LAS float* red = (LAS float*)(lds + 73728);
        for (int it = bid; it < 2 * 96; it += G) { const int l = it / 96, cb = it % 96;
            for (int i = tid; i < 17 * 1024; i += 512) { const int b = i >> 10, k = i & 1023; const float cv = b < 16 ? a.in(I_C)[b * 1024 + k] : a.in(I_CCTX)[k]; A[i] = siluf_(cv); }
            __syncthreads();
            gemv17(A, red, a.in(I_WMOD) + (size_t)l * 1024 * 6144, 6144, cb * 64, 64, MOD + (size_t)l * 17 * 6144, 6144, cb * 64, a.in(I_BMOD) + (size_t)l * 6144 + cb * 64, tid);
        }
        LAS float* scr = (LAS float*)(lds + wave * 16384);
        for (int it = gw; it < 2 * 6144; it += NGW) { const int l = it / 6144; int r = it % 6144; unsigned char* wl = ws + WS_W + (size_t)l * W_LAYER;
            if (r < 1408) { const int kb = r / 88, nb = r % 88, n0 = 32 * nb; transpose_item(a.in(I_WIN) + (size_t)l * 1024 * DIN, DIN, n0 < 1280 ? n0 : n0 + 8, (bf16_t*)(wl + W_IN), 1024, n0, 64 * kb, scr, lane); continue; } r -= 1408;
            if (r < 512) { const int kb = r / 32, nb = r % 32; transpose_item(a.in(I_WOUT) + (size_t)l * 1024 * 1024, 1024, 32 * nb, (bf16_t*)(wl + W_OUT), 1024, 32 * nb, 64 * kb, scr, lane); continue; } r -= 512;
            if (r < 2816) { const int kb = r / 176, nb = r % 176, n0 = 32 * nb, pn = n0 >> 8, bj = (n0 >> 7) & 1, j = n0 & 127;
                transpose_item((bj ? a.in(I_WUP) : a.in(I_WGATE)) + (size_t)l * 1024 * DFF, DFF, 128 * pn + j, (bf16_t*)(wl + W_GU), 1024, n0, 64 * kb, scr, lane); continue; } r -= 2816;
            { const int kb = r / 32, nb = r % 32; transpose_item(a.in(I_WDOWN) + (size_t)l * DFF * 1024, 1024, 32 * nb, (bf16_t*)(wl + W_DOWN), DFF, 32 * nb, 64 * kb, scr, lane); }
        }
        const int gt = bid * 512 + tid;
        if (gt < 2 * 8192) { const int l = gt >> 13, j = (gt >> 10) & 7, k = gt & 1023; WDT[gt] = a.in(I_WIN)[(size_t)l * 1024 * DIN + (size_t)k * DIN + 1280 + j]; }
        if (gt < 1024) { const int pos = gt >> 4, j = gt & 15; const float invf = __builtin_amdgcn_exp2f(-(float)j * 0.8304820237218406f); const float ang = (float)pos * invf; ROPE[gt * 2] = __cosf(ang); ROPE[gt * 2 + 1] = __sinf(ang); }
    }
    cg::this_grid().sync();
    {
        PHASE_IDS();
        float* MOD = (float*)(ws + WS_MOD); float* BIAS_IN = (float*)(ws + WS_BIAS_IN); float* BIAS_DT = (float*)(ws + WS_BIAS_DT); float* BIAS_GU = (float*)(ws + WS_BIAS_GU);
        float* ROWPART = (float*)(ws + WS_ROWPART); bf16_t* HB = (bf16_t*)(ws + WS_HB);
        LAS float* A = (LAS float*)lds; LAS float* red = (LAS float*)(lds + 73728);
        for (int it = bid; it < 2 * 133; it += G) { const int l = it / 133, r = it % 133; const int chunk = r < 45 ? 0 : 3;
            for (int i = tid; i < 17 * 1024; i += 512) { const int b = i >> 10, k = i & 1023; A[i] = MOD[(size_t)l * 17 * 6144 + (size_t)b * 6144 + chunk * 1024 + k]; }
            __syncthreads();
            if (r < 44) gemv17(A, red, a.in(I_WIN) + (size_t)l * 1024 * DIN, DIN, (64 * r < 1280 ? 64 * r : 64 * r + 8), 64, BIAS_IN + (size_t)l * 17 * NU, NU, 64 * r, nullptr, tid);
            else if (r == 44) gemv17(A, red, a.in(I_WIN) + (size_t)l * 1024 * DIN, DIN, 1280, 8, BIAS_DT + (size_t)l * 17 * 8, 8, 0, nullptr, tid);
            else { const int n0 = 64 * (r - 45), pn = n0 >> 8, bj = (n0 >> 7) & 1, j = n0 & 127;
                gemv17(A, red, (bj ? a.in(I_WUP) : a.in(I_WGATE)) + (size_t)l * 1024 * DFF, DFF, 128 * pn + j, 64, BIAS_GU + (size_t)l * 17 * NGU, NGU, n0, nullptr, tid); }
        }
        for (int row = gw; row < M_ALL; row += NGW) {
            const bool isctx = row >= M_LAT; const int b = isctx ? 16 : row >> 11;
            const float* xr = isctx ? a.in(I_CTX) + (size_t)(row - M_LAT) * DM : a.in(I_X) + (size_t)row * DM;
            const float* g = a.in(I_N1G); const float* sc = MOD + (size_t)b * 6144 + 1024;
            float ss = 0.f;
#pragma unroll
            for (int j = 0; j < 4; ++j) { const int col = (lane + 64 * j) * 4; const f32x4 v = *(const f32x4*)(xr + col); const f32x4 gg = *(const f32x4*)(g + col), s4 = *(const f32x4*)(sc + col);
                ss += (v.x * v.x + v.y * v.y) + (v.z * v.z + v.w * v.w); const f32x4 p = v * (gg * (s4 + 1.0f));
                u32x2 w; w.x = cvt_pk_bf16(p.x, p.y); w.y = cvt_pk_bf16(p.z, p.w); *(u32x2*)(HB + (size_t)row * DM + col) = w; }
            ss = wave_sum(ss);
            if (lane < 4) { f32x4 o = {0.f, 0.f, 0.f, 0.f}; if (lane == 0) o.x = ss; *(f32x4*)(ROWPART + (size_t)row * 16 + lane * 4) = o; }
        }
    }
    GRID_BAR();

    for (int l = 0; l < 2; ++l) {
        const int nM = (l == 0) ? 144 : 128;
        for (int rep = 0; rep < REP_P1; ++rep) {
            if (rep) GRID_BAR();
            PHASE_IDS();
            bf16_t* HB = (bf16_t*)(ws + WS_HB); float* rp1 = (float*)(ws + WS_ROWPART) + (size_t)(2 * l) * ROWPART_STRIDE;
            pg8::Gemm g{HB, (const bf16_t*)(ws + WS_W + (size_t)l * W_LAYER + W_IN), 1024}; pg8::TileOrder S; S.init(nM, 11, G, bid, l == 0 ? 0 : 112);
            pg8::EpiIn E{(bf16_t*)(ws + WS_U), rp1, (const float*)(ws + WS_BIAS_IN) + (size_t)l * 17 * NU, (const float*)(ws + WS_ROPE)};
            pg8::gemm_phase<pg8::EpiIn, true>(lds, g, S, E, wave0);
            LAS float* WT = (LAS float*)lds;
            const float* WDT = (const float*)(ws + WS_WDT); const float* BIAS_DT = (const float*)(ws + WS_BIAS_DT); float* DT = (float*)(ws + WS_DT);
            for (int i = tid; i < 8192; i += 512) WT[i] = WDT[l * 8192 + i];
            __syncthreads();
            for (int row = gw; row < M_ALL; row += NGW) {
                const bool isctx = row >= M_LAT; const int b = isctx ? 16 : row >> 11;
                float acc[8];
#pragma unroll
                for (int j = 0; j < 8; ++j) acc[j] = 0.f;
#pragma unroll
                for (int kk = 0; kk < 2; ++kk) { const u32x4 x = *(const u32x4*)(HB + (size_t)row * DM + 8 * lane + 512 * kk);
                    const float xf[8] = {bflo(x[0]), bfhi(x[0]), bflo(x[1]), bfhi(x[1]), bflo(x[2]), bfhi(x[2]), bflo(x[3]), bfhi(x[3])};
#pragma unroll
                    for (int j = 0; j < 8; ++j) { const f32x4 w0 = *(const LAS f32x4*)(WT + j * 1024 + 8 * lane + 512 * kk), w1 = *(const LAS f32x4*)(WT + j * 1024 + 8 * lane + 512 * kk + 4);
                        acc[j] += (xf[0] * w0[0] + xf[1] * w0[1]) + (xf[2] * w0[2] + xf[3] * w0[3]) + (xf[4] * w1[0] + xf[5] * w1[1]) + (xf[6] * w1[2] + xf[7] * w1[3]); } }
#pragma unroll
                for (int j = 0; j < 8; ++j) acc[j] = wave_sum(acc[j]);
                const float rstd = pg8::row_rstd(rp1, row);
                float mine = acc[0];
#pragma unroll
                for (int j = 1; j < 8; ++j) mine = (lane == j) ? acc[j] : mine;
                if (lane < 8) { const float raw = mine * rstd + BIAS_DT[(size_t)l * 17 * 8 + b * 8 + lane] + a.in(I_SDTB)[l * 8 + lane]; DT[(size_t)row * 8 + lane] = softplusf_(raw); }
            }
        }
        GRID_BAR();
        {
            PHASE_IDS();
            for (int ci = gw; ci < M_ALL / 128; ci += NGW) ssd_chunk_scan(a, l, ci, lane);
            preconv_rows(a, l, gw, NGW, lane);
        }
        GRID_BAR();
        for (int rep = 0; rep < REP_P2; ++rep) {
            if (rep) GRID_BAR();
            PHASE_IDS();
            const bf16_t* U = (const bf16_t*)(ws + WS_U); bf16_t* MIX = (bf16_t*)(ws + WS_MIX);
            float lam, lam_init;
            { const float* lv = a.in(I_DALAM) + (size_t)l * 256; const float s1 = wave_sum(lv[lane] * lv[64 + lane]), s2 = wave_sum(lv[128 + lane] * lv[192 + lane]);
              lam_init = 0.8f - 0.6f * __expf(-0.3f * (float)l); lam = uniformf(__expf(s1) - __expf(s2) + lam_init); lam_init = uniformf(lam_init); }
            const float* subg = a.in(I_DASG) + (size_t)l * 128;
            for (int u = vcu; u < 1024; u += G) {
                if (u < 128) { if (!(rep && P2_SKIP_SSD_ON_REP)) ssd_unit(a, lds, l, u >> 3, (u >> 1) & 3, u & 1, tid); }
                else if (u < 256) { if (!(rep && P2_SKIP_RG_ON_REP)) rg_unit(a, lds, l, (u - 128) >> 3, ((u - 128) >> 1) & 3, (u - 128) & 1, tid); }
                else if (u < 320) { if (l == 0 && !(rep && P2_SKIP_ATT_ON_REP)) { const int b = (u - 256) >> 2, h = (u - 256) & 3; att::attn_unit(lds, U, MIX, M_LAT + b * CTXL, 0, 0, M_LAT + b * CTXL, 4, h, lam, 1.0f - lam_init, subg, tid); } }
                else if (u >= 512 && !(rep && P2_SKIP_ATT_ON_REP)) { const int aidx = u - 512, bh = aidx >> 3, qb = aidx & 7, b = bh >> 2, h = bh & 3;
                    att::attn_unit(lds, U, MIX, b * SEQ + qb * 256, b * SEQ, 32, M_LAT + b * CTXL, 4, h, lam, 1.0f - lam_init, subg, tid); }
                __syncthreads();
            }
        }
        GRID_BAR();
        {
            PHASE_IDS();
            const int nrows = (l == 0) ? M_ALL : M_LAT;
            for (int row = gw; row < nrows; row += NGW) ssd_combine_row(a, l, row, lane);
        }
        GRID_BAR();
        {
            PHASE_IDS();
            const float* modl = (const float*)(ws + WS_MOD) + (size_t)l * 17 * 6144; float* HCTX = (float*)(ws + WS_HCTX);
            pg8::Gemm g{(const bf16_t*)(ws + WS_MIX), (const bf16_t*)(ws + WS_W + (size_t)l * W_LAYER + W_OUT), 1024}; pg8::TileOrder S; S.init(nM, 4, G, bid, 0);
            pg8::EpiRes E{l == 0 ? a.in(I_X) : (const float*)a.out(), l == 0 ? a.in(I_CTX) : (const float*)HCTX, a.out(), HCTX, modl + 2 * 1024, (bf16_t*)(ws + WS_HB), a.in(I_N2G) + (size_t)l * 1024, modl + 4 * 1024,
                          (float*)(ws + WS_ROWPART) + (size_t)(2 * l + 1) * ROWPART_STRIDE};
            pg8::gemm_phase<pg8::EpiRes, true>(lds, g, S, E, wave0);
        }
        GRID_BAR();
        for (int rep = 0; rep < REP_P4; ++rep) {
            if (rep) GRID_BAR();
            PHASE_IDS();
            pg8::Gemm g{(const bf16_t*)(ws + WS_HB), (const bf16_t*)(ws + WS_W + (size_t)l * W_LAYER + W_GU), 1024}; pg8::TileOrder S; S.init(nM, 22, G, bid, 0);
            pg8::EpiGLU E{(bf16_t*)(ws + WS_U), (const float*)(ws + WS_ROWPART) + (size_t)(2 * l + 1) * ROWPART_STRIDE, (const float*)(ws + WS_BIAS_GU) + (size_t)l * 17 * NGU};
            pg8::gemm_phase<pg8::EpiGLU, true>(lds, g, S, E, wave0);
        }
        GRID_BAR();
        {
            PHASE_IDS();
            const float* MOD = (const float*)(ws + WS_MOD); float* HCTX = (float*)(ws + WS_HCTX);
            pg8::Gemm g{(const bf16_t*)(ws + WS_U), (const bf16_t*)(ws + WS_W + (size_t)l * W_LAYER + W_DOWN), DFF}; pg8::TileOrder S; S.init(nM, 4, G, bid, 0);
            pg8::EpiRes E{(const float*)a.out(), (const float*)HCTX, a.out(), HCTX, MOD + (size_t)l * 17 * 6144 + 5 * 1024, l == 0 ? (bf16_t*)(ws + WS_HB) : nullptr, a.in(I_N1G) + 1024, MOD + (size_t)17 * 6144 + 1024,
                          (float*)(ws + WS_ROWPART) + (size_t)(2 * l + 2) * ROWPART_STRIDE};
            pg8::gemm_phase<pg8::EpiRes, true>(lds, g, S, E, wave0);
        }
        GRID_BAR();
    }
    {
        PHASE_IDS();
        const float* rpf = (const float*)(ws + WS_ROWPART) + (size_t)4 * ROWPART_STRIDE; const float* g = a.in(I_FNG); float* outp = a.out();
        for (int row = gw; row < M_LAT; row += NGW) {
            const float rstd = pg8::row_rstd(rpf, row); float* o = outp + (size_t)row * DM;
#pragma unroll
            for (int j = 0; j < 4; ++j) { const int col = (lane + 64 * j) * 4; const f32x4 v = *(const f32x4*)(o + col), gg = *(const f32x4*)(g + col); *(f32x4*)(o + col) = v * rstd * gg; }
        }
    }
}

extern "C" void kernel_launch(void* const* d_in, const int* in_sizes, int n_in, void* d_out, int out_size, void* d_ws, size_t ws_size, hipStream_t stream) {
    static int grid = 0;
    if (grid == 0) {
        if (n_in != N_IN || in_sizes[0] != M_LAT * DM || out_size != M_LAT * DM || ws_size < WS_END) {
            fprintf(stderr, "kernel_launch: unexpected shapes (n_in %d, in0 %d, out %d, ws %zu); nothing launched\n", n_in, n_in > 0 ? in_sizes[0] : -1, out_size, ws_size); grid = -1; return; }
        int dev = 0, cus = 0, per_cu = 0;
        if (hipGetDevice(&dev) != hipSuccess || hipDeviceGetAttribute(&cus, hipDeviceAttributeMultiprocessorCount, dev) != hipSuccess) { grid = -1; return; }
        if (hipFuncSetAttribute((const void*)hybrid_fwd, hipFuncAttributeMaxDynamicSharedMemorySize, LDS_BYTES) != hipSuccess) { fprintf(stderr, "kernel_launch: hipFuncSetAttribute failed\n"); grid = -1; return; }
        if (hipOccupancyMaxActiveBlocksPerMultiprocessor(&per_cu, (const void*)hybrid_fwd, 512, LDS_BYTES) != hipSuccess || per_cu < 1) { fprintf(stderr, "kernel_launch: occupancy query says %d\n", per_cu); (void)hipGetLastError(); grid = -1; return; }
        grid = cus * (per_cu < 1 ? 1 : 1);
    }
    if (grid < 0) return;
    if (hipMemsetAsync(d_ws, 0, 65536, stream) != hipSuccess) { fprintf(stderr, "kernel_launch: memset failed\n"); return; }
    Args a{};
    for (int i = 0; i < N_IN; ++i) a.in[i] = (const float*)d_in[i];
    a.out = (float*)d_out; a.ws = (unsigned char*)d_ws;
    void* args[] = {&a};
    hipError_t e = hipLaunchCooperativeKernel((const void*)hybrid_fwd, dim3(grid), dim3(512), args, LDS_BYTES, stream);
    if (e != hipSuccess) fprintf(stderr, "kernel_launch: cooperative launch failed: %s (grid %d)\n", hipGetErrorString(e), grid);
}
```

Before: 3.568 ms.

## Prefetch epilogue loads, batch row passes, and overlap weight conversion across phases

Several unrelated changes are bundled. GEMM epilogues now prefetch the residual and rope rows one or two iterations ahead, and gather the per-row norm sums with a shuffle reduction. Row-wise passes (input norm, combine, final norm) process three rows per wave to raise memory-level parallelism. Fast rcp/rsq/sqrt intrinsics replace divisions, barriers in the RG-LRU and SSD chunk loops are moved to overlap DMA with compute, and layer-1 weight conversion and bias work are moved into idle workgroups at the tail of layer-0 GEMM phases. This adds register pressure and slightly lower numerical precision, and the barrier moves risk subtle races.

New measurement: 3.245 ms. 1.1x faster.

```diff
diff --git a/kernel.hip b/kernel.hip
--- a/kernel.hip
+++ b/kernel.hip
@@ -64,12 +64,13 @@
 DI float bf2f(unsigned v) { return __builtin_bit_cast(float, v << 16); }
 DI float bflo(unsigned w) { return __builtin_bit_cast(float, w << 16); }
 DI float bfhi(unsigned w) { return __builtin_bit_cast(float, w & 0xffff0000u); }
-DI float sigmoidf_(float x) { return 1.0f / (1.0f + __expf(-x)); }
-DI float siluf_(float x) { return x / (1.0f + __expf(-x)); }
+DI float rcpf_(float x) { return __builtin_amdgcn_rcpf(x); }
+DI float sigmoidf_(float x) { return rcpf_(1.0f + __expf(-x)); }
+DI float siluf_(float x) { return x * rcpf_(1.0f + __expf(-x)); }
 DI float log1p_small(float e) { return e < 1e-3f ? e * (1.0f - 0.5f * e) : __logf(1.0f + e); }
 DI float softplusf_(float x) { return fmaxf(x, 0.f) + log1p_small(__expf(-fabsf(x))); }
 DI float neg_expm1(float x) { return x > -0.02f ? -x * (1.0f + x * (0.5f + x * 0.16666667f)) : 1.0f - __expf(x); }
-DI float gelu_tanh(float x) { const float u = 0.7978845608028654f * (x + 0.044715f * x * x * x); return x / (1.0f + __expf(-2.0f * u)); }
+DI float gelu_tanh(float x) { const float u = 0.7978845608028654f * (x + 0.044715f * x * x * x); return x * rcpf_(1.0f + __expf(-2.0f * u)); }
 DI float uniformf(float v) { return __builtin_bit_cast(float, __builtin_amdgcn_readfirstlane(__builtin_bit_cast(int, v))); }
 DI float wave_sum(float v) {
 #pragma unroll
@@ -200,7 +201,18 @@
     const f32x4* rp = (const f32x4*)(rowpart + (size_t)row * 16);
     const f32x4 a = rp[0], b = rp[1], c = rp[2], d = rp[3];
     const float s = ((a.x + a.y) + (a.z + a.w)) + ((b.x + b.y) + (b.z + b.w)) + ((c.x + c.y) + (c.z + c.w)) + ((d.x + d.y) + (d.z + d.w));
-    return 1.0f / sqrtf(s * (1.0f / DM) + EPS);
+    return __builtin_amdgcn_rsqf(s * (1.0f / DM) + EPS);
+}
+DI void row_rstd8(const float* rowpart, int row0, int fq, float (&rs)[2][4]) {
+    f32x4 p[2][4];
+#pragma unroll
+    for (int ai = 0; ai < 2; ++ai)
+#pragma unroll
+        for (int m = 0; m < 4; ++m) p[ai][m] = *(const f32x4*)(rowpart + (size_t)(row0 + ai * HALF + m * 16) * 16 + 4 * fq);
+#pragma unroll
+    for (int ai = 0; ai < 2; ++ai)
+#pragma unroll
+        for (int m = 0; m < 4; ++m) { float s = (p[ai][m].x + p[ai][m].y) + (p[ai][m].z + p[ai][m].w); s += __shfl_xor(s, 16); s += __shfl_xor(s, 32); rs[ai][m] = __builtin_amdgcn_rsqf(s * (1.0f / DM) + EPS); }
 }
 
 struct EpiIn {
@@ -212,41 +224,45 @@
         const float osc = (kind == 1) ? QSCALE : 1.0f;
         const int colb = u.pn * BM + wc * 32 + 8 * fq;
         const float* bp = bias + (size_t)bidx * NU + colb;
+        const int row0 = u.pm * BM + wr * 64 + fr;
+        float rs[2][4]; row_rstd8(rowpart, row0, fq, rs);
         f32x4 bv[2][2];
 #pragma unroll
         for (int bj = 0; bj < 2; ++bj)
 #pragma unroll
             for (int n = 0; n < 2; ++n) bv[bj][n] = *(const f32x4*)(bp + bj * HALF + 4 * n);
-#pragma unroll
-        for (int ai = 0; ai < 2; ++ai)
-#pragma unroll
-            for (int m = 0; m < 4; ++m) {
-                const int row = u.pm * BM + ai * HALF + wr * 64 + m * 16 + fr;
-                const float rstd = row_rstd(rowpart, row);
-                f32x4 cs[4];
-                if (dorope) { const int t = row & (SEQ - 1); const int pos = (wc & 1) ? (t & 63) : (t >> 6);
-                    const f32x4* rp = (const f32x4*)(rope + (size_t)(pos * 16 + 8 * (fq & 1)) * 2);
-                    cs[0] = rp[0]; cs[1] = rp[1]; cs[2] = rp[2]; cs[3] = rp[3]; }
-                bf16_t* rowp = U + (size_t)row * NU + colb;
-#pragma unroll
-                for (int bj = 0; bj < 2; ++bj) {
-                    f32x4 v0 = acc[ai][bj][m][0] * rstd + bv[bj][0], v1 = acc[ai][bj][m][1] * rstd + bv[bj][1];
-                    if (kind != 0) {
-                        float x[8] = {v0[0], v0[1], v0[2], v0[3], v1[0], v1[1], v1[2], v1[3]};
-#pragma unroll
-                        for (int i = 0; i < 8; ++i) {
-                            const float p = __shfl_xor(x[i], 32);
-                            if (dorope) { const float co = cs[i >> 1][(i & 1) * 2], si = cs[i >> 1][(i & 1) * 2 + 1];
-                                x[i] = (fq < 2) ? (x[i] * co - p * si) : (p * si + x[i] * co); }
-                            x[i] *= osc;
-                        }
-                        v0 = (f32x4){x[0], x[1], x[2], x[3]}; v1 = (f32x4){x[4], x[5], x[6], x[7]};
+        f32x4 csn[4];
+#define EPI_ROPE_LD(it_) do { const int t_ = (row0 + ((it_) >> 2) * HALF + ((it_) & 3) * 16) & (SEQ - 1); const int pos_ = (wc & 1) ? (t_ & 63) : (t_ >> 6); \
+            const f32x4* rp_ = (const f32x4*)(rope + (size_t)(pos_ * 16 + 8 * (fq & 1)) * 2); csn[0] = rp_[0]; csn[1] = rp_[1]; csn[2] = rp_[2]; csn[3] = rp_[3]; } while (0)
+        if (dorope) EPI_ROPE_LD(0);
+#pragma unroll
+        for (int it = 0; it < 8; ++it) {
+            const int ai = it >> 2, m = it & 3;
+            const int row = row0 + ai * HALF + m * 16;
+            const float rstd = rs[ai][m];
+            f32x4 cs[4];
+            if (dorope) { cs[0] = csn[0]; cs[1] = csn[1]; cs[2] = csn[2]; cs[3] = csn[3]; if (it < 7) EPI_ROPE_LD(it + 1); }
+            bf16_t* rowp = U + (size_t)row * NU + colb;
+#pragma unroll
+            for (int bj = 0; bj < 2; ++bj) {
+                f32x4 v0 = acc[ai][bj][m][0] * rstd + bv[bj][0], v1 = acc[ai][bj][m][1] * rstd + bv[bj][1];
+                if (kind != 0) {
+                    float x[8] = {v0[0], v0[1], v0[2], v0[3], v1[0], v1[1], v1[2], v1[3]};
+#pragma unroll
+                    for (int i = 0; i < 8; ++i) {
+                        const float p = __shfl_xor(x[i], 32);
+                        if (dorope) { const float co = cs[i >> 1][(i & 1) * 2], si = cs[i >> 1][(i & 1) * 2 + 1];
+                            x[i] = (fq < 2) ? (x[i] * co - p * si) : (p * si + x[i] * co); }
+                        x[i] *= osc;
                     }
-                    u32x4 w; w.x = cvt_pk_bf16(v0[0], v0[1]); w.y = cvt_pk_bf16(v0[2], v0[3]); w.z = cvt_pk_bf16(v1[0], v1[1]); w.w = cvt_pk_bf16(v1[2], v1[3]);
-                    *(u32x4*)(rowp + bj * HALF) = w;
+                    v0 = (f32x4){x[0], x[1], x[2], x[3]}; v1 = (f32x4){x[4], x[5], x[6], x[7]};
                 }
-                asm volatile("" ::: "memory");
-            }
+                u32x4 w; w.x = cvt_pk_bf16(v0[0], v0[1]); w.y = cvt_pk_bf16(v0[2], v0[3]); w.z = cvt_pk_bf16(v1[0], v1[1]); w.w = cvt_pk_bf16(v1[2], v1[3]);
+                *(u32x4*)(rowp + bj * HALF) = w;
+            }
+            asm volatile("" ::: "memory");
+        }
+#undef EPI_ROPE_LD
     }
 };
 
@@ -258,38 +274,46 @@
     __device__ __forceinline__ void operator()(const f32x4 (&acc)[2][2][4][2], const Unit& u, int wr, int wc, int fr, int fq) const {
         const bool isctx = u.pm >= 128; const int bidx = isctx ? 16 : (u.pm >> 3);
         const int colb = u.pn * BM + wc * 32 + 8 * fq;
+        const int row0 = u.pm * BM + wr * 64 + fr;
+        const float* hi0 = (isctx ? hin_ctx + (size_t)(row0 - M_LAT) * DM : hin_lat + (size_t)row0 * DM) + colb;
+        float* ho0 = (isctx ? hout_ctx + (size_t)(row0 - M_LAT) * DM : hout_lat + (size_t)row0 * DM) + colb;
+        f32x4 hq[2][4];
+#define EPI_H_LD(it_, slot_) do { const float* hp_ = hi0 + (size_t)(((it_) >> 2) * HALF + ((it_) & 3) * 16) * DM; \
+            hq[slot_][0] = *(const f32x4*)(hp_); hq[slot_][1] = *(const f32x4*)(hp_ + 4); hq[slot_][2] = *(const f32x4*)(hp_ + HALF); hq[slot_][3] = *(const f32x4*)(hp_ + HALF + 4); } while (0)
+        EPI_H_LD(0, 0); EPI_H_LD(1, 1);
         f32x4 gv[2][2], gm[2][2];
 #pragma unroll
         for (int bj = 0; bj < 2; ++bj)
 #pragma unroll
             for (int n = 0; n < 2; ++n) {
                 gv[bj][n] = *(const f32x4*)(gate + (size_t)bidx * 6144 + colb + bj * HALF + 4 * n);
-                if (HBo) { const f32x4 g = *(const f32x4*)(gnext + colb + bj * HALF + 4 * n), s = *(const f32x4*)(scnext + (size_t)bidx * 6144 + colb + bj * HALF + 4 * n); gm[bj][n] = g * (s + 1.0f); }
+                if (HBo) { const f32x4 g = *(const f32x4*)(gnext + colb + bj * HALF + 4 * n), sc4 = *(const f32x4*)(scnext + (size_t)bidx * 6144 + colb + bj * HALF + 4 * n); gm[bj][n] = g * (sc4 + 1.0f); }
                 else gm[bj][n] = (f32x4){0.f, 0.f, 0.f, 0.f};
             }
 #pragma unroll
-        for (int ai = 0; ai < 2; ++ai)
-#pragma unroll
-            for (int m = 0; m < 4; ++m) {
-                const int row = u.pm * BM + ai * HALF + wr * 64 + m * 16 + fr;
-                const float* hi_ = isctx ? hin_ctx + (size_t)(row - M_LAT) * DM : hin_lat + (size_t)row * DM;
-                float* ho_ = isctx ? hout_ctx + (size_t)(row - M_LAT) * DM : hout_lat + (size_t)row * DM;
-                float ss = 0.f;
-#pragma unroll
-                for (int bj = 0; bj < 2; ++bj) {
-                    const int col = colb + bj * HALF;
-                    const f32x4 h0 = *(const f32x4*)(hi_ + col), h1 = *(const f32x4*)(hi_ + col + 4);
-                    const f32x4 n0 = h0 + gv[bj][0] * acc[ai][bj][m][0], n1 = h1 + gv[bj][1] * acc[ai][bj][m][1];
-                    *(f32x4*)(ho_ + col) = n0; *(f32x4*)(ho_ + col + 4) = n1;
-                    ss += (n0[0] * n0[0] + n0[1] * n0[1]) + (n0[2] * n0[2] + n0[3] * n0[3]) + (n1[0] * n1[0] + n1[1] * n1[1]) + (n1[2] * n1[2] + n1[3] * n1[3]);
-                    if (HBo) { const f32x4 p0 = n0 * gm[bj][0], p1 = n1 * gm[bj][1];
-                        u32x4 w; w.x = cvt_pk_bf16(p0[0], p0[1]); w.y = cvt_pk_bf16(p0[2], p0[3]); w.z = cvt_pk_bf16(p1[0], p1[1]); w.w = cvt_pk_bf16(p1[2], p1[3]);
-                        *(u32x4*)(HBo + (size_t)row * DM + col) = w; }
-                }
-                ss += __shfl_xor(ss, 16); ss += __shfl_xor(ss, 32);
-                if (fq == 0) rowpart[(size_t)row * 16 + u.pn * 4 + wc] = ss;
-                asm volatile("" ::: "memory");
-            }
+        for (int it = 0; it < 8; ++it) {
+            const int ai = it >> 2, m = it & 3;
+            const int roff = ai * HALF + m * 16;
+            f32x4 hc[4];
+#pragma unroll
+            for (int q = 0; q < 4; ++q) hc[q] = hq[it & 1][q];
+            if (it + 2 < 8) EPI_H_LD(it + 2, it & 1);
+            float* ho_ = ho0 + (size_t)roff * DM;
+            float ss = 0.f;
+#pragma unroll
+            for (int bj = 0; bj < 2; ++bj) {
+                const f32x4 n0 = hc[2 * bj] + gv[bj][0] * acc[ai][bj][m][0], n1 = hc[2 * bj + 1] + gv[bj][1] * acc[ai][bj][m][1];
+                *(f32x4*)(ho_ + bj * HALF) = n0; *(f32x4*)(ho_ + bj * HALF + 4) = n1;
+                ss += (n0[0] * n0[0] + n0[1] * n0[1]) + (n0[2] * n0[2] + n0[3] * n0[3]) + (n1[0] * n1[0] + n1[1] * n1[1]) + (n1[2] * n1[2] + n1[3] * n1[3]);
+                if (HBo) { const f32x4 p0 = n0 * gm[bj][0], p1 = n1 * gm[bj][1];
+                    u32x4 w; w.x = cvt_pk_bf16(p0[0], p0[1]); w.y = cvt_pk_bf16(p0[2], p0[3]); w.z = cvt_pk_bf16(p1[0], p1[1]); w.w = cvt_pk_bf16(p1[2], p1[3]);
+                    *(u32x4*)(HBo + (size_t)(row0 + roff) * DM + colb + bj * HALF) = w; }
+            }
+            ss += __shfl_xor(ss, 16); ss += __shfl_xor(ss, 32);
+            if (fq == 0) rowpart[(size_t)(row0 + roff) * 16 + u.pn * 4 + wc] = ss;
+            asm volatile("" ::: "memory");
+        }
+#undef EPI_H_LD
     }
 };
 
@@ -298,6 +322,8 @@
     __device__ __forceinline__ void operator()(const f32x4 (&acc)[2][2][4][2], const Unit& u, int wr, int wc, int fr, int fq) const {
         const bool isctx = u.pm >= 128; const int bidx = isctx ? 16 : (u.pm >> 3);
         const float* bp = bias + (size_t)bidx * NGU + u.pn * BM + wc * 32 + 8 * fq;
+        const int row0 = u.pm * BM + wr * 64 + fr;
+        float rs[2][4]; row_rstd8(rowpart, row0, fq, rs);
         f32x4 bv[2][2];
 #pragma unroll
         for (int bj = 0; bj < 2; ++bj)
@@ -307,8 +333,8 @@
         for (int ai = 0; ai < 2; ++ai)
 #pragma unroll
             for (int m = 0; m < 4; ++m) {
-                const int row = u.pm * BM + ai * HALF + wr * 64 + m * 16 + fr;
-                const float rstd = row_rstd(rowpart, row);
+                const int row = row0 + ai * HALF + m * 16;
+                const float rstd = rs[ai][m];
                 float o[8];
 #pragma unroll
                 for (int n = 0; n < 2; ++n) { const f32x4 g = acc[ai][0][m][n] * rstd + bv[0][n], uu = acc[ai][1][m][n] * rstd + bv[1][n];
@@ -316,7 +342,6 @@
                     for (int e = 0; e < 4; ++e) o[4 * n + e] = siluf_(g[e]) * uu[e]; }
                 u32x4 w; w.x = cvt_pk_bf16(o[0], o[1]); w.y = cvt_pk_bf16(o[2], o[3]); w.z = cvt_pk_bf16(o[4], o[5]); w.w = cvt_pk_bf16(o[6], o[7]);
                 *(u32x4*)(HID + (size_t)row * DFF + u.pn * HALF + wc * 32 + 8 * fq) = w;
-                asm volatile("" ::: "memory");
             }
     }
 };
@@ -340,6 +365,7 @@
 #pragma unroll
     for (int b = 0; b < 17; ++b) acc[b] = 0.f;
     const float* wp = W + (size_t)(ks * 128) * ldw + col0 + (col < ncols ? col : 0);
+#pragma unroll 4
     for (int k4 = 0; k4 < 32; ++k4) {
         const float w0 = wp[0], w1 = wp[ldw], w2 = wp[2 * (size_t)ldw], w3 = wp[3 * (size_t)ldw]; wp += 4 * (size_t)ldw;
 #pragma unroll
@@ -414,17 +440,21 @@
                     __builtin_amdgcn_global_load_lds((const unsigned*)(RGS + (size_t)(rowbase + row) * 256 + chb + 8 * pc), (LAS unsigned*)((LAS unsigned char*)RT + (2 * wid + k) * 1024), 16, 0, 0); }
             }
             { f32x16 za = {}, zx = {}; const int row = 32 * wid + r32;
-#pragma unroll
-              for (int ks = 0; ks < 4; ++ks) { const bf16x8 af = *(const LAS bf16x8*)(XCT + swz128(row, 2 * ks + hi));
-                  za = __builtin_amdgcn_mfma_f32_32x32x16_bf16(af, wfa[ks], za, 0, 0, 0); zx = __builtin_amdgcn_mfma_f32_32x32x16_bf16(af, wfx[ks], zx, 0, 0, 0); }
+              bf16x8 af[4]; float xcv[16];
+#pragma unroll
+              for (int ks = 0; ks < 4; ++ks) af[ks] = *(const LAS bf16x8*)(XCT + swz128(row, 2 * ks + hi));
+#pragma unroll
+              for (int i = 0; i < 16; ++i) { const int tt = 32 * wid + crow(i, hi); xcv[i] = bf2f(*(const LAS bf16_t*)(XCT + swz128(tt, cj >> 3) + (cj & 7) * 2)); }
+              LDS_WAIT(); __syncthreads();
+              if (blk + 1 < 9) RG_DMA_XC(blk + 1);
+#pragma unroll
+              for (int ks = 0; ks < 4; ++ks) { za = __builtin_amdgcn_mfma_f32_32x32x16_bf16(af[ks], wfa[ks], za, 0, 0, 0); zx = __builtin_amdgcn_mfma_f32_32x32x16_bf16(af[ks], wfx[ks], zx, 0, 0, 0); }
 #pragma unroll
               for (int i = 0; i < 16; ++i) { const int tt = 32 * wid + crow(i, hi);
-                  const float xcv = bf2f(*(const LAS bf16_t*)(XCT + swz128(tt, cj >> 3) + (cj & 7) * 2));
                   const float r = sigmoidf_(za[i] + ba), ig = sigmoidf_(zx[i] + bxb);
                   const float la = sp8 * r;
-                  AA[tt * 32 + r32] = __expf(la); BX[tt * 32 + r32] = sqrtf(neg_expm1(2.0f * la)) * (ig * xcv); } }
+                  const float av = __expf(la); AA[tt * 32 + r32] = av; BX[tt * 32 + r32] = __builtin_amdgcn_sqrtf(fmaxf(1.0f - av * av, 0.f)) * (ig * xcv[i]); } }
             __syncthreads();
-            if (blk + 1 < 9) RG_DMA_XC(blk + 1);
             { float Ap = 1.f, Hh = 0.f;
 #pragma unroll
               for (int k = 0; k < 16; ++k) { const int tt = 16 * s + (dir ? 15 - k : k); const float av = AA[tt * 32 + c], bv = BX[tt * 32 + c]; Hh = av * Hh + bv; Ap *= av; }
@@ -490,6 +520,7 @@
 #pragma unroll
             for (int t = 0; t < 4; ++t) w[t] = cvt_pk_bf16(bflo(x[t]) * f, bfhi(x[t]) * f);
             *(LAS u32x4*)(BD + tr64_st(sr, 8 * p8)) = w; }
+        __syncthreads();
         {
             f32x16 accy = {}, acco = {};
             const float cs_l = CSL[32 * lb + r32];
@@ -518,7 +549,6 @@
                     YS[(size_t)grow * 256 + head * 64 + 32 * ph + r32] = accy[r] + __expf(CSL[ll]) * acco[r]; }
             }
         }
-        __syncthreads();
         if (wid < 4) {
             f32x16 sacc = {};
             const int xa = (int)(uintptr_t)XT + tr_rd_base(lane) + pb * 512, xbd = (int)(uintptr_t)BD + tr_rd_base(lane) + nb * 512;
@@ -530,36 +560,43 @@
                 sacc = __builtin_amdgcn_mfma_f32_32x32x16_bf16(PKV(al0, ah0), PKV(bl0, bh0), sacc, 0, 0, 0);
                 sacc = __builtin_amdgcn_mfma_f32_32x32x16_bf16(PKV(al1, ah1), PKV(bl1, bh1), sacc, 0, 0, 0);
             }
-            const float e_end = __expf(cs_end); const int n = 32 * nb + r32;
-#pragma unroll
-            for (int r = 0; r < 16; ++r) { Hreg[r] = e_end * Hreg[r] + sacc[r]; const int p = 32 * pb + crow(r, hi);
-                *(LAS bf16_t*)(HL + swz128(p, n >> 3) + (n & 7) * 2) = (bf16_t)f2bf(Hreg[r]); }
-        }
+            const float e_end = __expf(cs_end);
+#pragma unroll
+            for (int r = 0; r < 16; ++r) Hreg[r] = e_end * Hreg[r] + sacc[r];
+        }
+        __syncthreads();
+        if (wid < 4) { const int n = 32 * nb + r32;
+#pragma unroll
+            for (int r = 0; r < 16; ++r) { const int p = 32 * pb + crow(r, hi); *(LAS bf16_t*)(HL + swz128(p, n >> 3) + (n & 7) * 2) = (bf16_t)f2bf(Hreg[r]); } }
     }
     asm volatile("s_waitcnt vmcnt(0)" ::: "memory"); __syncthreads();
 #undef SSD_CHUNK
 #undef SSD_DMA
 }
 
-DI void ssd_combine_row(const KA a, int l, int row, int lane) {
+template <int R> DI void ssd_combine_rows(const KA a, int l, int row0, int rstep, int nrows, int lane) {
     unsigned char* ws = a.ws();
     const bf16_t* U = (const bf16_t*)(ws + WS_U); const bf16_t* XA = (const bf16_t*)(ws + WS_XBCA); const float* YS = (const float*)(ws + WS_HB); bf16_t* MIX = (bf16_t*)(ws + WS_MIX);
     const int ch = 4 * lane, head = lane >> 4;
-    const u32x2 xx = *(const u32x2*)(XA + (size_t)row * 512 + ch);
-    const float xv[4] = {bflo(xx[0]), bfhi(xx[0]), bflo(xx[1]), bfhi(xx[1])};
+    u32x2 xx[R], zz[R]; f32x4 yf[R], yb[R];
+#pragma unroll
+    for (int r = 0; r < R; ++r) { const int row = row0 + r * rstep; if (row < nrows) {
+        xx[r] = *(const u32x2*)(XA + (size_t)row * 512 + ch); zz[r] = *(const u32x2*)(U + (size_t)row * NU + C_SZ + ch);
+        yf[r] = *(const f32x4*)(YS + (size_t)row * 256 + ch); yb[r] = *(const f32x4*)(YS + (size_t)M_ALL * 256 + (size_t)row * 256 + ch); } }
     const float dsk = a.in(I_SD)[l * 4 + head];
-    const f32x4 yf = *(const f32x4*)(YS + (size_t)row * 256 + ch), yb = *(const f32x4*)(YS + (size_t)M_ALL * 256 + (size_t)row * 256 + ch);
-    const u32x2 zz = *(const u32x2*)(U + (size_t)row * NU + C_SZ + ch);
-    const float z[4] = {bflo(zz[0]), bfhi(zz[0]), bflo(zz[1]), bfhi(zz[1])};
-    float o[4]; float ss = 0.f;
-#pragma unroll
-    for (int e = 0; e < 4; ++e) { const float y = xv[e] * dsk + yf[e] + yb[e]; o[e] = y * siluf_(z[e]); ss += o[e] * o[e]; }
-#pragma unroll
-    for (int sft = 1; sft < 32; sft <<= 1) ss += __shfl_xor(ss, sft);
-    const float rs = 1.0f / sqrtf(ss * (1.0f / 128.0f) + EPS);
     const f32x4 g = *(const f32x4*)(a.in(I_SNG) + (size_t)l * 256 + ch);
-    u32x2 w; w.x = cvt_pk_bf16(o[0] * rs * g[0], o[1] * rs * g[1]); w.y = cvt_pk_bf16(o[2] * rs * g[2], o[3] * rs * g[3]);
-    *(u32x2*)(MIX + (size_t)row * DM + 256 + ch) = w;
+#pragma unroll
+    for (int r = 0; r < R; ++r) { const int row = row0 + r * rstep; if (row < nrows) {
+        const float xv[4] = {bflo(xx[r][0]), bfhi(xx[r][0]), bflo(xx[r][1]), bfhi(xx[r][1])};
+        const float z[4] = {bflo(zz[r][0]), bfhi(zz[r][0]), bflo(zz[r][1]), bfhi(zz[r][1])};
+        float o[4]; float ss = 0.f;
+#pragma unroll
+        for (int e = 0; e < 4; ++e) { const float y = xv[e] * dsk + yf[r][e] + yb[r][e]; o[e] = y * siluf_(z[e]); ss += o[e] * o[e]; }
+#pragma unroll
+        for (int sft = 1; sft < 32; sft <<= 1) ss += __shfl_xor(ss, sft);
+        const float rs = __builtin_amdgcn_rsqf(ss * (1.0f / 128.0f) + EPS);
+        u32x2 w; w.x = cvt_pk_bf16(o[0] * rs * g[0], o[1] * rs * g[1]); w.y = cvt_pk_bf16(o[2] * rs * g[2], o[3] * rs * g[3]);
+        *(u32x2*)(MIX + (size_t)row * DM + 256 + ch) = w; } }
 }
 
 DI void preconv_rows(const KA a, int l, int gw, int NGW, int lane) {
@@ -574,26 +611,32 @@
     { const f32x4 b0 = *(const f32x4*)(a.in(I_SCB) + (size_t)l * 512 + 8 * lane), b1 = *(const f32x4*)(a.in(I_SCB) + (size_t)l * 512 + 8 * lane + 4), r0 = *(const f32x4*)(a.in(I_RGCB) + (size_t)l * 256 + 4 * lane);
 #pragma unroll
       for (int e = 0; e < 4; ++e) { bs8[e] = b0[e]; bs8[4 + e] = b1[e]; br4[e] = r0[e]; } }
-    for (int row = gw; row < M_ALL; row += NGW) {
-        const bool isctx = row >= M_LAT; const int t = isctx ? (row - M_LAT) & (CTXL - 1) : row & (SEQ - 1); const int seglen = isctx ? CTXL : SEQ;
-        float v[8], r[4];
-#pragma unroll
-        for (int e = 0; e < 8; ++e) v[e] = bs8[e];
-#pragma unroll
-        for (int e = 0; e < 4; ++e) r[e] = br4[e];
-#pragma unroll
-        for (int j = 0; j < 4; ++j) { const int ts = t + j - 2;
-            if (ts >= 0 && ts < seglen) { const bf16_t* up = U + (size_t)(row + j - 2) * NU;
-                const u32x4 x = *(const u32x4*)(up + C_XBC + 8 * lane); const u32x2 y = *(const u32x2*)(up + C_RGX + 4 * lane);
-#pragma unroll
-                for (int e = 0; e < 4; ++e) { v[2 * e] += ws8[j][2 * e] * bflo(x[e]); v[2 * e + 1] += ws8[j][2 * e + 1] * bfhi(x[e]); }
-                r[0] += wr4[j][0] * bflo(y[0]); r[1] += wr4[j][1] * bfhi(y[0]); r[2] += wr4[j][2] * bflo(y[1]); r[3] += wr4[j][3] * bfhi(y[1]); } }
-        u32x4 w;
-#pragma unroll
-        for (int e = 0; e < 4; ++e) w[e] = cvt_pk_bf16(siluf_(v[2 * e]), siluf_(v[2 * e + 1]));
-        *(u32x4*)(XA + (size_t)row * 512 + 8 * lane) = w;
-        u32x2 w2; w2.x = cvt_pk_bf16(r[0], r[1]); w2.y = cvt_pk_bf16(r[2], r[3]);
-        *(u32x2*)(XC + (size_t)row * 256 + 4 * lane) = w2;
+    for (int row0 = gw; row0 < M_ALL; row0 += 2 * NGW) {
+        u32x4 x[2][4]; u32x2 y[2][4];
+#pragma unroll
+        for (int q = 0; q < 2; ++q) { const int row = row0 + q * NGW; if (row < M_ALL) {
+            const bool isctx = row >= M_LAT; const int t = isctx ? (row - M_LAT) & (CTXL - 1) : row & (SEQ - 1); const int seglen = isctx ? CTXL : SEQ;
+#pragma unroll
+            for (int j = 0; j < 4; ++j) { const int ts = t + j - 2; x[q][j] = (u32x4){0u, 0u, 0u, 0u}; y[q][j] = (u32x2){0u, 0u};
+                if (ts >= 0 && ts < seglen) { const bf16_t* up = U + (size_t)(row + j - 2) * NU; x[q][j] = *(const u32x4*)(up + C_XBC + 8 * lane); y[q][j] = *(const u32x2*)(up + C_RGX + 4 * lane); } } } }
+#pragma unroll
+        for (int q = 0; q < 2; ++q) { const int row = row0 + q * NGW; if (row < M_ALL) {
+            float v[8], r[4];
+#pragma unroll
+            for (int e = 0; e < 8; ++e) v[e] = bs8[e];
+#pragma unroll
+            for (int e = 0; e < 4; ++e) r[e] = br4[e];
+#pragma unroll
+            for (int j = 0; j < 4; ++j) {
+#pragma unroll
+                for (int e = 0; e < 4; ++e) { v[2 * e] += ws8[j][2 * e] * bflo(x[q][j][e]); v[2 * e + 1] += ws8[j][2 * e + 1] * bfhi(x[q][j][e]); }
+                r[0] += wr4[j][0] * bflo(y[q][j][0]); r[1] += wr4[j][1] * bfhi(y[q][j][0]); r[2] += wr4[j][2] * bflo(y[q][j][1]); r[3] += wr4[j][3] * bfhi(y[q][j][1]); }
+            u32x4 w;
+#pragma unroll
+            for (int e = 0; e < 4; ++e) w[e] = cvt_pk_bf16(siluf_(v[2 * e]), siluf_(v[2 * e + 1]));
+            *(u32x4*)(XA + (size_t)row * 512 + 8 * lane) = w;
+            u32x2 w2; w2.x = cvt_pk_bf16(r[0], r[1]); w2.y = cvt_pk_bf16(r[2], r[3]);
+            *(u32x2*)(XC + (size_t)row * 256 + 4 * lane) = w2; } }
     }
 }
 DI void ssd_chunk_scan(const KA a, int l, int ci, int lane) {
@@ -739,7 +782,7 @@
 #pragma unroll
     for (int d = 0; d < 4; ++d) gsub[d] = subg[32 * d + r32] * outscale;
 #pragma unroll
-    for (int r = 0; r < 16; ++r) { const float rs = 1.0f / sqrtf(ssq[r] * (1.0f / 128.0f) + EPS);
+    for (int r = 0; r < 16; ++r) { const float rs = __builtin_amdgcn_rsqf(ssq[r] * (1.0f / 128.0f) + EPS);
         bf16_t* op = MIX + (size_t)(qrow0 + wid * 32 + crow(r, hi)) * DM + 512 + h * 128 + r32;
 #pragma unroll
         for (int d = 0; d < 4; ++d) op[32 * d] = (bf16_t)f2bf(oA[d][r] * rs * gsub[d]); }
@@ -805,6 +848,32 @@
     __syncthreads();
 }
 
+DI void convert_weights(const KA a, int l, int widx, int nw, int lane, LAS float* scr) {
+    unsigned char* wl = a.ws() + WS_W + (size_t)l * W_LAYER;
+    for (int it = widx; it < 6144; it += nw) { int r = it;
+        if (r < 1408) { const int kb = r / 88, nb = r % 88, n0 = 32 * nb; transpose_item(a.in(I_WIN) + (size_t)l * 1024 * DIN, DIN, n0 < 1280 ? n0 : n0 + 8, (bf16_t*)(wl + W_IN), 1024, n0, 64 * kb, scr, lane); continue; } r -= 1408;
+        if (r < 512) { const int kb = r / 32, nb = r % 32; transpose_item(a.in(I_WOUT) + (size_t)l * 1024 * 1024, 1024, 32 * nb, (bf16_t*)(wl + W_OUT), 1024, 32 * nb, 64 * kb, scr, lane); continue; } r -= 512;
+        if (r < 2816) { const int kb = r / 176, nb = r % 176, n0 = 32 * nb, pn = n0 >> 8, bj = (n0 >> 7) & 1, j = n0 & 127;
+            transpose_item((bj ? a.in(I_WUP) : a.in(I_WGATE)) + (size_t)l * 1024 * DFF, DFF, 128 * pn + j, (bf16_t*)(wl + W_GU), 1024, n0, 64 * kb, scr, lane); continue; } r -= 2816;
+        { const int kb = r / 32, nb = r % 32; transpose_item(a.in(I_WDOWN) + (size_t)l * DFF * 1024, 1024, 32 * nb, (bf16_t*)(wl + W_DOWN), DFF, 32 * nb, 64 * kb, scr, lane); }
+    }
+}
+DI void bias_items(const KA a, int l, int bidx, int nb, int tid, LAS unsigned char* lds) {
+    unsigned char* ws = a.ws();
+    const float* MOD = (const float*)(ws + WS_MOD); float* BIAS_IN = (float*)(ws + WS_BIAS_IN); float* BIAS_DT = (float*)(ws + WS_BIAS_DT); float* BIAS_GU = (float*)(ws + WS_BIAS_GU);
+    LAS float* A = (LAS float*)lds; LAS float* red = (LAS float*)(lds + 73728);
+    for (int r = bidx; r < 133; r += nb) { const int chunk = r < 45 ? 0 : 3;
+#pragma unroll
+        for (int q = 0; q < 9; ++q) { const int i4 = tid + 512 * q; if (i4 < 17 * 256) { const int b = i4 >> 8, k = (i4 & 255) * 4;
+            *(LAS f32x4*)(A + i4 * 4) = *(const f32x4*)(MOD + (size_t)l * 17 * 6144 + (size_t)b * 6144 + chunk * 1024 + k); } }
+        __syncthreads();
+        if (r < 44) gemv17(A, red, a.in(I_WIN) + (size_t)l * 1024 * DIN, DIN, (64 * r < 1280 ? 64 * r : 64 * r + 8), 64, BIAS_IN + (size_t)l * 17 * NU, NU, 64 * r, nullptr, tid);
+        else if (r == 44) gemv17(A, red, a.in(I_WIN) + (size_t)l * 1024 * DIN, DIN, 1280, 8, BIAS_DT + (size_t)l * 17 * 8, 8, 0, nullptr, tid);
+        else { const int n0 = 64 * (r - 45), pn = n0 >> 8, bj = (n0 >> 7) & 1, j = n0 & 127;
+            gemv17(A, red, (bj ? a.in(I_WUP) : a.in(I_WGATE)) + (size_t)l * 1024 * DFF, DFF, 128 * pn + j, 64, BIAS_GU + (size_t)l * 17 * NGU, NGU, n0, nullptr, tid); }
+    }
+}
+
 __global__ void __launch_bounds__(512) hybrid_fwd(Args args_unused) {
     extern __shared__ __attribute__((aligned(16))) unsigned char lds_raw[];
     LAS unsigned char* lds = (LAS unsigned char*)lds_raw;
@@ -812,6 +881,7 @@
     const int G = gridDim.x, bid = blockIdx.x;
     const int vcu = (G % 8 == 0) ? (bid % 8) * (G / 8) + bid / 8 : bid;
     const int NGW = G * 8;
+    const bool vcu_is_bid = true;
 #define PHASE_IDS() const KA a = ka_fresh(); unsigned char* const ws = a.ws(); const int lane = lane_fresh(), wave = launder_s(wave0), tid = wave * 64 + lane, gw = vcu * 8 + wave; (void)tid; (void)gw; (void)ws
     {
         const KA a = ka_fresh(); unsigned* bar = (unsigned*)a.ws(); const unsigned x = (unsigned)__builtin_amdgcn_readfirstlane((int)xb_xcc_id());
@@ -822,23 +892,19 @@
 #define GRID_BAR() do { const KA a_ = ka_fresh(); XcdBarrier xb_; xb_.bar = (unsigned*)a_.ws(); xb_.x = (unsigned)__builtin_amdgcn_readfirstlane((int)xb_xcc_id()); xb_.st = (volatile LAS unsigned*)(lds + 143360); \
         xcd_barrier(xb_, launder_s(wave0) * 64 + lane_fresh()); } while (0)
 
+    for (int rep0 = 0; rep0 < REP_P0; ++rep0) {
     {
         PHASE_IDS();
         float* MOD = (float*)(ws + WS_MOD); float* ROPE = (float*)(ws + WS_ROPE); float* WDT = (float*)(ws + WS_WDT);
         LAS float* A = (LAS float*)lds; LAS float* red = (LAS float*)(lds + 73728);
         for (int it = bid; it < 2 * 96; it += G) { const int l = it / 96, cb = it % 96;
-            for (int i = tid; i < 17 * 1024; i += 512) { const int b = i >> 10, k = i & 1023; const float cv = b < 16 ? a.in(I_C)[b * 1024 + k] : a.in(I_CCTX)[k]; A[i] = siluf_(cv); }
+#pragma unroll
+            for (int q = 0; q < 9; ++q) { const int i4 = tid + 512 * q; if (i4 < 17 * 256) { const int b = i4 >> 8, k = (i4 & 255) * 4; const f32x4 cv = *(const f32x4*)(b < 16 ? a.in(I_C) + b * 1024 + k : a.in(I_CCTX) + k);
+                *(LAS f32x4*)(A + i4 * 4) = (f32x4){siluf_(cv.x), siluf_(cv.y), siluf_(cv.z), siluf_(cv.w)}; } }
             __syncthreads();
             gemv17(A, red, a.in(I_WMOD) + (size_t)l * 1024 * 6144, 6144, cb * 64, 64, MOD + (size_t)l * 17 * 6144, 6144, cb * 64, a.in(I_BMOD) + (size_t)l * 6144 + cb * 64, tid);
         }
-        LAS float* scr = (LAS float*)(lds + wave * 16384);
-        for (int it = gw; it < 2 * 6144; it += NGW) { const int l = it / 6144; int r = it % 6144; unsigned char* wl = ws + WS_W + (size_t)l * W_LAYER;
-            if (r < 1408) { const int kb = r / 88, nb = r % 88, n0 = 32 * nb; transpose_item(a.in(I_WIN) + (size_t)l * 1024 * DIN, DIN, n0 < 1280 ? n0 : n0 + 8, (bf16_t*)(wl + W_IN), 1024, n0, 64 * kb, scr, lane); continue; } r -= 1408;
-            if (r < 512) { const int kb = r / 32, nb = r % 32; transpose_item(a.in(I_WOUT) + (size_t)l * 1024 * 1024, 1024, 32 * nb, (bf16_t*)(wl + W_OUT), 1024, 32 * nb, 64 * kb, scr, lane); continue; } r -= 512;
-            if (r < 2816) { const int kb = r / 176, nb = r % 176, n0 = 32 * nb, pn = n0 >> 8, bj = (n0 >> 7) & 1, j = n0 & 127;
-                transpose_item((bj ? a.in(I_WUP) : a.in(I_WGATE)) + (size_t)l * 1024 * DFF, DFF, 128 * pn + j, (bf16_t*)(wl + W_GU), 1024, n0, 64 * kb, scr, lane); continue; } r -= 2816;
-            { const int kb = r / 32, nb = r % 32; transpose_item(a.in(I_WDOWN) + (size_t)l * DFF * 1024, 1024, 32 * nb, (bf16_t*)(wl + W_DOWN), DFF, 32 * nb, 64 * kb, scr, lane); }
-        }
+        convert_weights(a, 0, gw, NGW, lane, (LAS float*)(lds + wave * 16384));
         const int gt = bid * 512 + tid;
         if (gt < 2 * 8192) { const int l = gt >> 13, j = (gt >> 10) & 7, k = gt & 1023; WDT[gt] = a.in(I_WIN)[(size_t)l * 1024 * DIN + (size_t)k * DIN + 1280 + j]; }
         if (gt < 1024) { const int pos = gt >> 4, j = gt & 15; const float invf = __builtin_amdgcn_exp2f(-(float)j * 0.8304820237218406f); const float ang = (float)pos * invf; ROPE[gt * 2] = __cosf(ang); ROPE[gt * 2 + 1] = __sinf(ang); }
@@ -848,29 +914,31 @@
         PHASE_IDS();
         float* MOD = (float*)(ws + WS_MOD); float* BIAS_IN = (float*)(ws + WS_BIAS_IN); float* BIAS_DT = (float*)(ws + WS_BIAS_DT); float* BIAS_GU = (float*)(ws + WS_BIAS_GU);
         float* ROWPART = (float*)(ws + WS_ROWPART); bf16_t* HB = (bf16_t*)(ws + WS_HB);
-        LAS float* A = (LAS float*)lds; LAS float* red = (LAS float*)(lds + 73728);
-        for (int it = bid; it < 2 * 133; it += G) { const int l = it / 133, r = it % 133; const int chunk = r < 45 ? 0 : 3;
-            for (int i = tid; i < 17 * 1024; i += 512) { const int b = i >> 10, k = i & 1023; A[i] = MOD[(size_t)l * 17 * 6144 + (size_t)b * 6144 + chunk * 1024 + k]; }
-            __syncthreads();
-            if (r < 44) gemv17(A, red, a.in(I_WIN) + (size_t)l * 1024 * DIN, DIN, (64 * r < 1280 ? 64 * r : 64 * r + 8), 64, BIAS_IN + (size_t)l * 17 * NU, NU, 64 * r, nullptr, tid);
-            else if (r == 44) gemv17(A, red, a.in(I_WIN) + (size_t)l * 1024 * DIN, DIN, 1280, 8, BIAS_DT + (size_t)l * 17 * 8, 8, 0, nullptr, tid);
-            else { const int n0 = 64 * (r - 45), pn = n0 >> 8, bj = (n0 >> 7) & 1, j = n0 & 127;
-                gemv17(A, red, (bj ? a.in(I_WUP) : a.in(I_WGATE)) + (size_t)l * 1024 * DFF, DFF, 128 * pn + j, 64, BIAS_GU + (size_t)l * 17 * NGU, NGU, n0, nullptr, tid); }
-        }
-        for (int row = gw; row < M_ALL; row += NGW) {
-            const bool isctx = row >= M_LAT; const int b = isctx ? 16 : row >> 11;
-            const float* xr = isctx ? a.in(I_CTX) + (size_t)(row - M_LAT) * DM : a.in(I_X) + (size_t)row * DM;
-            const float* g = a.in(I_N1G); const float* sc = MOD + (size_t)b * 6144 + 1024;
-            float ss = 0.f;
-#pragma unroll
-            for (int j = 0; j < 4; ++j) { const int col = (lane + 64 * j) * 4; const f32x4 v = *(const f32x4*)(xr + col); const f32x4 gg = *(const f32x4*)(g + col), s4 = *(const f32x4*)(sc + col);
-                ss += (v.x * v.x + v.y * v.y) + (v.z * v.z + v.w * v.w); const f32x4 p = v * (gg * (s4 + 1.0f));
-                u32x2 w; w.x = cvt_pk_bf16(p.x, p.y); w.y = cvt_pk_bf16(p.z, p.w); *(u32x2*)(HB + (size_t)row * DM + col) = w; }
-            ss = wave_sum(ss);
-            if (lane < 4) { f32x4 o = {0.f, 0.f, 0.f, 0.f}; if (lane == 0) o.x = ss; *(f32x4*)(ROWPART + (size_t)row * 16 + lane * 4) = o; }
+        bias_items(a, 0, bid, G, tid, lds);
+        const int nheavy = 0;
+        const int gwx = (vcu_is_bid ? (bid - nheavy) * 8 + wave : gw), NGWX = vcu_is_bid ? (G - nheavy) * 8 : NGW;
+        if (!vcu_is_bid || bid >= nheavy)
+        for (int row0 = gwx; row0 < M_ALL; row0 += 3 * NGWX) {
+            f32x4 xv[3][4];
+#pragma unroll
+            for (int q = 0; q < 3; ++q) { const int row = row0 + q * NGWX; if (row < M_ALL) { const bool isctx = row >= M_LAT;
+                const float* xr = isctx ? a.in(I_CTX) + (size_t)(row - M_LAT) * DM : a.in(I_X) + (size_t)row * DM;
+#pragma unroll
+                for (int j = 0; j < 4; ++j) xv[q][j] = *(const f32x4*)(xr + (lane + 64 * j) * 4); } }
+#pragma unroll
+            for (int q = 0; q < 3; ++q) { const int row = row0 + q * NGWX; if (row < M_ALL) { const bool isctx = row >= M_LAT; const int b = isctx ? 16 : row >> 11;
+                const float* g = a.in(I_N1G); const float* sc = MOD + (size_t)b * 6144 + 1024;
+                float ss = 0.f;
+#pragma unroll
+                for (int j = 0; j < 4; ++j) { const int col = (lane + 64 * j) * 4; const f32x4 v = xv[q][j]; const f32x4 gg = *(const f32x4*)(g + col), s4 = *(const f32x4*)(sc + col);
+                    ss += (v.x * v.x + v.y * v.y) + (v.z * v.z + v.w * v.w); const f32x4 p = v * (gg * (s4 + 1.0f));
+                    u32x2 w; w.x = cvt_pk_bf16(p.x, p.y); w.y = cvt_pk_bf16(p.z, p.w); *(u32x2*)(HB + (size_t)row * DM + col) = w; }
+                ss = wave_sum(ss);
+                if (lane < 4) { f32x4 o = {0.f, 0.f, 0.f, 0.f}; if (lane == 0) o.x = ss; *(f32x4*)(ROWPART + (size_t)row * 16 + lane * 4) = o; } } }
         }
     }
     GRID_BAR();
+    }
 
     for (int l = 0; l < 2; ++l) {
         const int nM = (l == 0) ? 144 : 128;
@@ -885,24 +953,29 @@
             const float* WDT = (const float*)(ws + WS_WDT); const float* BIAS_DT = (const float*)(ws + WS_BIAS_DT); float* DT = (float*)(ws + WS_DT);
             for (int i = tid; i < 8192; i += 512) WT[i] = WDT[l * 8192 + i];
             __syncthreads();
-            for (int row = gw; row < M_ALL; row += NGW) {
-                const bool isctx = row >= M_LAT; const int b = isctx ? 16 : row >> 11;
-                float acc[8];
-#pragma unroll
-                for (int j = 0; j < 8; ++j) acc[j] = 0.f;
-#pragma unroll
-                for (int kk = 0; kk < 2; ++kk) { const u32x4 x = *(const u32x4*)(HB + (size_t)row * DM + 8 * lane + 512 * kk);
-                    const float xf[8] = {bflo(x[0]), bfhi(x[0]), bflo(x[1]), bfhi(x[1]), bflo(x[2]), bfhi(x[2]), bflo(x[3]), bfhi(x[3])};
-#pragma unroll
-                    for (int j = 0; j < 8; ++j) { const f32x4 w0 = *(const LAS f32x4*)(WT + j * 1024 + 8 * lane + 512 * kk), w1 = *(const LAS f32x4*)(WT + j * 1024 + 8 * lane + 512 * kk + 4);
-                        acc[j] += (xf[0] * w0[0] + xf[1] * w0[1]) + (xf[2] * w0[2] + xf[3] * w0[3]) + (xf[4] * w1[0] + xf[5] * w1[1]) + (xf[6] * w1[2] + xf[7] * w1[3]); } }
-#pragma unroll
-                for (int j = 0; j < 8; ++j) acc[j] = wave_sum(acc[j]);
-                const float rstd = pg8::row_rstd(rp1, row);
-                float mine = acc[0];
-#pragma unroll
-                for (int j = 1; j < 8; ++j) mine = (lane == j) ? acc[j] : mine;
-                if (lane < 8) { const float raw = mine * rstd + BIAS_DT[(size_t)l * 17 * 8 + b * 8 + lane] + a.in(I_SDTB)[l * 8 + lane]; DT[(size_t)row * 8 + lane] = softplusf_(raw); }
+            for (int row0 = gw; row0 < M_ALL; row0 += NGW) {
+                u32x4 xr[1][2];
+#pragma unroll
+                for (int q = 0; q < 1; ++q) { const int row = row0 + q * NGW; if (row < M_ALL) { xr[q][0] = *(const u32x4*)(HB + (size_t)row * DM + 8 * lane); xr[q][1] = *(const u32x4*)(HB + (size_t)row * DM + 8 * lane + 512); } }
+#pragma unroll
+                for (int q = 0; q < 1; ++q) { const int row = row0 + q * NGW; if (row < M_ALL) {
+                    const bool isctx = row >= M_LAT; const int b = isctx ? 16 : row >> 11;
+                    float acc[8];
+#pragma unroll
+                    for (int j = 0; j < 8; ++j) acc[j] = 0.f;
+#pragma unroll
+                    for (int kk = 0; kk < 2; ++kk) { const u32x4 x = xr[q][kk];
+                        const float xf[8] = {bflo(x[0]), bfhi(x[0]), bflo(x[1]), bfhi(x[1]), bflo(x[2]), bfhi(x[2]), bflo(x[3]), bfhi(x[3])};
+#pragma unroll
+                        for (int j = 0; j < 8; ++j) { const f32x4 w0 = *(const LAS f32x4*)(WT + j * 1024 + 8 * lane + 512 * kk), w1 = *(const LAS f32x4*)(WT + j * 1024 + 8 * lane + 512 * kk + 4);
+                            acc[j] += (xf[0] * w0[0] + xf[1] * w0[1]) + (xf[2] * w0[2] + xf[3] * w0[3]) + (xf[4] * w1[0] + xf[5] * w1[1]) + (xf[6] * w1[2] + xf[7] * w1[3]); } }
+#pragma unroll
+                    for (int j = 0; j < 8; ++j) acc[j] = wave_sum(acc[j]);
+                    const float rstd = pg8::row_rstd(rp1, row);
+                    float mine = acc[0];
+#pragma unroll
+                    for (int j = 1; j < 8; ++j) mine = (lane == j) ? acc[j] : mine;
+                    if (lane < 8) { const float raw = mine * rstd + BIAS_DT[(size_t)l * 17 * 8 + b * 8 + lane] + a.in(I_SDTB)[l * 8 + lane]; DT[(size_t)row * 8 + lane] = softplusf_(raw); } } }
             }
         }
         GRID_BAR();
@@ -933,7 +1006,7 @@
         {
             PHASE_IDS();
             const int nrows = (l == 0) ? M_ALL : M_LAT;
-            for (int row = gw; row < nrows; row += NGW) ssd_combine_row(a, l, row, lane);
+            for (int row = gw; row < nrows; row += 3 * NGW) ssd_combine_rows<3>(a, l, row, NGW, nrows, lane);
         }
         GRID_BAR();
         {
@@ -943,6 +1016,10 @@
             pg8::EpiRes E{l == 0 ? a.in(I_X) : (const float*)a.out(), l == 0 ? a.in(I_CTX) : (const float*)HCTX, a.out(), HCTX, modl + 2 * 1024, (bf16_t*)(ws + WS_HB), a.in(I_N2G) + (size_t)l * 1024, modl + 4 * 1024,
                           (float*)(ws + WS_ROWPART) + (size_t)(2 * l + 1) * ROWPART_STRIDE};
             pg8::gemm_phase<pg8::EpiRes, true>(lds, g, S, E, wave0);
+            if (l == 0) {
+                const int nwg = nM * 4, nh3 = (nwg > 2 * G) ? ((nwg - 2 * G) < G ? (nwg - 2 * G) : G) : 0, nl = (G - nh3) > 0 ? (G - nh3) : G, li = (G - nh3) > 0 ? bid - nh3 : bid;
+                if (li >= 0) convert_weights(a, 1, li * 8 + wave, nl * 8, lane, (LAS float*)(lds + wave * 16384));
+            }
         }
         GRID_BAR();
         for (int rep = 0; rep < REP_P4; ++rep) {
@@ -960,16 +1037,26 @@
             pg8::EpiRes E{(const float*)a.out(), (const float*)HCTX, a.out(), HCTX, MOD + (size_t)l * 17 * 6144 + 5 * 1024, l == 0 ? (bf16_t*)(ws + WS_HB) : nullptr, a.in(I_N1G) + 1024, MOD + (size_t)17 * 6144 + 1024,
                           (float*)(ws + WS_ROWPART) + (size_t)(2 * l + 2) * ROWPART_STRIDE};
             pg8::gemm_phase<pg8::EpiRes, true>(lds, g, S, E, wave0);
+            if (l == 0) {
+                const int nwg = nM * 4, nh3 = (nwg > 2 * G) ? ((nwg - 2 * G) < G ? (nwg - 2 * G) : G) : 0, nl = (G - nh3) > 0 ? (G - nh3) : G, li = (G - nh3) > 0 ? bid - nh3 : bid;
+                if (li >= 0) bias_items(a, 1, li, nl, tid, lds);
+            }
         }
         GRID_BAR();
     }
     {
         PHASE_IDS();
         const float* rpf = (const float*)(ws + WS_ROWPART) + (size_t)4 * ROWPART_STRIDE; const float* g = a.in(I_FNG); float* outp = a.out();
-        for (int row = gw; row < M_LAT; row += NGW) {
-            const float rstd = pg8::row_rstd(rpf, row); float* o = outp + (size_t)row * DM;
-#pragma unroll
-            for (int j = 0; j < 4; ++j) { const int col = (lane + 64 * j) * 4; const f32x4 v = *(const f32x4*)(o + col), gg = *(const f32x4*)(g + col); *(f32x4*)(o + col) = v * rstd * gg; }
+        for (int row0 = gw; row0 < M_LAT; row0 += 3 * NGW) {
+            f32x4 xv[3][4]; float rstd[3];
+#pragma unroll
+            for (int q = 0; q < 3; ++q) { const int row = row0 + q * NGW; if (row < M_LAT) { rstd[q] = pg8::row_rstd(rpf, row);
+#pragma unroll
+                for (int j = 0; j < 4; ++j) xv[q][j] = *(const f32x4*)(outp + (size_t)row * DM + (lane + 64 * j) * 4); } }
+#pragma unroll
+            for (int q = 0; q < 3; ++q) { const int row = row0 + q * NGW; if (row < M_LAT) {
+#pragma unroll
+                for (int j = 0; j < 4; ++j) { const int col = (lane + 64 * j) * 4; const f32x4 gg = *(const f32x4*)(g + col); *(f32x4*)(outp + (size_t)row * DM + col) = xv[q][j] * rstd[q] * gg; } } }
         }
     }
 }
```
